# Kernel tuning notes

Measured on AMD Instinct MI355X. Metric: run time of the kernel, lower is better.

The kernel has to match this reference:

```python
"""Hybrid diffusion / flow-matching backbone: DEPTH layers of one shared trunk over a context prefix and latent tokens.
Inputs: x (BATCH, SEQ, D_MODEL) noisy latent tokens on a GRID_W-wide grid; c (BATCH, D_MODEL) conditioning vector;
ctx (BATCH, CTX_LEN, D_MODEL) context tokens; c_ctx (D_MODEL,) learned context modulation vector; per-layer weights stacked on a leading DEPTH axis.
Output: (BATCH, SEQ, D_MODEL) latent stream after the final RMSNorm.
Each layer: adaLN-modulated RMSNorm -> single combined input projection -> four parallel mixers
(FNet 2-D DFT groups, differential attention with 2-D axial rotary, Conformer conv module, multi-scale pooling)
-> per-branch projection to D_MODEL -> per-channel sigmoid-gated sum -> output projection -> gated residual;
then adaLN-modulated RMSNorm -> gated MLP with depthwise conv (ConvGLU) -> gated residual.
Context tokens use the same weights, modulated by c_ctx, and read only context tokens.
"""
import math
import jax
import jax.numpy as jnp
from jax import lax

D_MODEL = 1024
BATCH = 2
SEQ = 8192
DEPTH = 2

GRID_W = 64
CTX_LEN = 256
EPS = 1e-6
F32 = jnp.float32

F_GROUPS = 4
F_GROUP_DIM = D_MODEL // 16
F_WIDTH = F_GROUPS * F_GROUP_DIM
DA_HEADS = 4
DA_QK_DIM = D_MODEL // 16
DA_V_DIM = 2 * DA_QK_DIM
DA_QK_WIDTH = DA_HEADS * 2 * DA_QK_DIM
DA_WIDTH = DA_HEADS * DA_V_DIM
ATT_SCALE = DA_QK_DIM ** -0.5
QBLOCK = 128
ROPE_BASE = 10000.0
CV_WIDTH = D_MODEL // 4
CONV_TAPS = 31
POOL_WINDOWS = (2, 4, 8, 16)
P_GROUP_DIM = D_MODEL // 16
P_WIDTH = len(POOL_WINDOWS) * P_GROUP_DIM
N_BRANCH = 4
D_FF = ((8 * D_MODEL // 3 + 127) // 128) * 128
FFN_TAPS = 3

OFF_F = 0
OFF_Q = OFF_F + F_WIDTH
OFF_K = OFF_Q + DA_QK_WIDTH
OFF_V = OFF_K + DA_QK_WIDTH
OFF_C = OFF_V + DA_WIDTH
OFF_P = OFF_C + 2 * CV_WIDTH
OFF_G = OFF_P + P_WIDTH
IN_WIDTH = OFF_G + N_BRANCH * D_MODEL


def rmsnorm(x, g):
    xf = x.astype(F32)
    y = xf * lax.rsqrt(jnp.mean(xf * xf, axis=-1, keepdims=True) + EPS)
    return (y * g.astype(F32)).astype(x.dtype)


def layernorm(x, g, b):
    xf = x.astype(F32)
    mu = jnp.mean(xf, axis=-1, keepdims=True)
    var = jnp.mean(jnp.square(xf - mu), axis=-1, keepdims=True)
    return ((xf - mu) * lax.rsqrt(var + EPS) * g.astype(F32) + b.astype(F32)).astype(x.dtype)


def dwconv(x, w, b):
    taps = w.shape[0]
    pad = (taps - 1) // 2
    y = lax.conv_general_dilated(x, w[:, None, :].astype(x.dtype), (1,), [(pad, taps - 1 - pad)],
                                 dimension_numbers=('NWC', 'WIO', 'NWC'),
                                 feature_group_count=x.shape[-1])
    return y + b


def axial_tables(rows, dtype):
    nf = DA_QK_DIM // 4
    inv = ROPE_BASE ** (-jnp.arange(nf, dtype=F32) / nf)
    r = jnp.repeat(jnp.arange(rows, dtype=F32), GRID_W)
    col = jnp.tile(jnp.arange(GRID_W, dtype=F32), rows)
    ar = r[:, None] * inv
    ac = col[:, None] * inv
    sh = (rows * GRID_W, 1, 1, nf)
    return (jnp.cos(ar).reshape(sh).astype(dtype), jnp.sin(ar).reshape(sh).astype(dtype),
            jnp.cos(ac).reshape(sh).astype(dtype), jnp.sin(ac).reshape(sh).astype(dtype))


def rot_half(x, cos, sin):
    m = x.shape[-1] // 2
    x1, x2 = x[..., :m], x[..., m:]
    return jnp.concatenate([x1 * cos - x2 * sin, x2 * cos + x1 * sin], axis=-1)


def axial_rope(x, rope):
    cos_r, sin_r, cos_c, sin_c = rope
    n = x.shape[-1] // 2
    return jnp.concatenate([rot_half(x[..., :n], cos_r, sin_r), rot_half(x[..., n:], cos_c, sin_c)], axis=-1)


def diff_attention(q, k, v, lam):
    b, lq = q.shape[0], q.shape[1]
    nb = lq // QBLOCK
    qb = (q * ATT_SCALE).reshape(b, nb, QBLOCK, DA_HEADS, 2, DA_QK_DIM).swapaxes(0, 1)

    def block(qi):
        s = jnp.einsum('bqhmd,bkhmd->bhmqk', qi, k).astype(F32)
        pr = jax.nn.softmax(s, axis=-1)
        w = pr[:, :, 0] - lam * pr[:, :, 1]
        return jnp.einsum('bhqk,bkhd->bqhd', w.astype(v.dtype), v)

    o = lax.map(block, qb)
    return o.swapaxes(0, 1).reshape(b, lq, DA_HEADS, DA_V_DIM)


def fourier_mix(u):
    b, l, _ = u.shape
    ug = u.astype(F32).reshape(b, l, F_GROUPS, F_GROUP_DIM)
    y = jnp.real(jnp.fft.fft2(ug, axes=(1, 3), norm='ortho'))
    return y.reshape(b, l, F_WIDTH).astype(u.dtype)


def conformer_conv(u, dw_w, dw_b, ln_g, ln_b):
    a, gt = jnp.split(u, 2, axis=-1)
    z = a * jax.nn.sigmoid(gt)
    z = dwconv(z, dw_w, dw_b)
    z = layernorm(z, ln_g, ln_b)
    return jax.nn.silu(z)


def multiscale_pool(u, pool_w, pool_scale):
    b, l, _ = u.shape
    uf = u.astype(F32)
    csum = jnp.concatenate([jnp.zeros((b, 1, P_WIDTH), F32), jnp.cumsum(uf, axis=1)], axis=1)
    t = jnp.arange(l)
    means = []
    for g, win in enumerate(POOL_WINDOWS):
        lo = jnp.clip(t - win // 2, 0, l - 1)
        hi = jnp.clip(t + win - win // 2 - 1, 0, l - 1)
        cs = csum[..., g * P_GROUP_DIM:(g + 1) * P_GROUP_DIM]
        cnt = (hi - lo + 1).astype(F32)[None, :, None]
        means.append((cs[:, hi + 1] - cs[:, lo]) / cnt)
    d = (jnp.concatenate(means, axis=-1) - uf).astype(u.dtype)
    d = d.reshape(b, l, len(POOL_WINDOWS), P_GROUP_DIM)
    y = jnp.einsum('blgc,gcd->blgd', d, pool_w).reshape(b, l, P_WIDTH)
    return y * pool_scale


def token_mixer(p, k_ctx, v_ctx, rope, lam, lam_init, subln_g, conv_dw_w, conv_dw_b, conv_ln_g, conv_ln_b,
                pool_w, pool_scale, wo_f, wo_a, wo_c, wo_p, w_out):
    b, l, _ = p.shape
    u_f = p[..., OFF_F:OFF_Q]
    q = p[..., OFF_Q:OFF_K].reshape(b, l, DA_HEADS, 2, DA_QK_DIM)
    k = p[..., OFF_K:OFF_V].reshape(b, l, DA_HEADS, 2, DA_QK_DIM)
    v = p[..., OFF_V:OFF_C].reshape(b, l, DA_HEADS, DA_V_DIM)
    u_c = p[..., OFF_C:OFF_P]
    u_p = p[..., OFF_P:OFF_G]
    gates = jax.nn.sigmoid(p[..., OFF_G:].astype(F32)).astype(p.dtype).reshape(b, l, N_BRANCH, D_MODEL)
    if rope is None:
        keys, vals = k, v
    else:
        q = axial_rope(q, rope)
        keys = jnp.concatenate([k_ctx, axial_rope(k, rope)], axis=1)
        vals = jnp.concatenate([v_ctx, v], axis=1)
    o_a = diff_attention(q, keys, vals, lam)
    o_a = (rmsnorm(o_a, subln_g) * (1.0 - lam_init)).reshape(b, l, DA_WIDTH)
    y = (gates[:, :, 0] * (fourier_mix(u_f) @ wo_f)
         + gates[:, :, 1] * (o_a @ wo_a)
         + gates[:, :, 2] * (conformer_conv(u_c, conv_dw_w, conv_dw_b, conv_ln_g, conv_ln_b) @ wo_c)
         + gates[:, :, 3] * (multiscale_pool(u_p, pool_w, pool_scale) @ wo_p))
    return y @ w_out


def conv_ffn(h, w_up, dw_w, dw_b, w_down):
    val, gt = jnp.split(h @ w_up, 2, axis=-1)
    gt = jax.nn.gelu(dwconv(gt, dw_w, dw_b), approximate=False)
    return (val * gt) @ w_down


def setup_inputs(seed: int = 0) -> dict:
    key = jax.random.key(seed)
    ks = jax.random.split(key, 30)

    def nrm(i, shape, s):
        return jax.random.normal(ks[i], shape, F32) * s

    L, D = DEPTH, D_MODEL
    return {
        "x": nrm(0, (BATCH, SEQ, D), 1.0),
        "c": nrm(1, (BATCH, D), 1.0),
        "ctx": nrm(2, (BATCH, CTX_LEN, D), 1.0),
        "c_ctx": nrm(3, (D,), 1.0),
        "norm1_g": 1.0 + nrm(4, (L, D), 0.02),
        "norm2_g": 1.0 + nrm(5, (L, D), 0.02),
        "ada_w": nrm(6, (L, D, 6 * D), 0.5 * D ** -0.5),
        "ada_b": nrm(7, (L, 6 * D), 0.02),
        "w_in": nrm(8, (L, D, IN_WIDTH), D ** -0.5),
        "lam_q1": nrm(9, (L, DA_QK_DIM), 0.1),
        "lam_k1": nrm(10, (L, DA_QK_DIM), 0.1),
        "lam_q2": nrm(11, (L, DA_QK_DIM), 0.1),
        "lam_k2": nrm(12, (L, DA_QK_DIM), 0.1),
        "subln_g": 1.0 + nrm(13, (L, DA_V_DIM), 0.02),
        "conv_dw_w": nrm(14, (L, CONV_TAPS, CV_WIDTH), CONV_TAPS ** -0.5),
        "conv_dw_b": nrm(15, (L, CV_WIDTH), 0.02),
        "conv_ln_g": 1.0 + nrm(16, (L, CV_WIDTH), 0.02),
        "conv_ln_b": nrm(17, (L, CV_WIDTH), 0.02),
        "pool_w": nrm(18, (L, len(POOL_WINDOWS), P_GROUP_DIM, P_GROUP_DIM), P_GROUP_DIM ** -0.5),
        "pool_scale": 1.0 + nrm(19, (L, P_WIDTH), 0.02),
        "wo_f": nrm(20, (L, F_WIDTH, D), F_WIDTH ** -0.5),
        "wo_a": nrm(21, (L, DA_WIDTH, D), DA_WIDTH ** -0.5),
        "wo_c": nrm(22, (L, CV_WIDTH, D), CV_WIDTH ** -0.5),
        "wo_p": nrm(23, (L, P_WIDTH, D), P_WIDTH ** -0.5),
        "w_out": nrm(24, (L, D, D), D ** -0.5),
        "w_up": nrm(25, (L, D, 2 * D_FF), D ** -0.5),
        "ffn_dw_w": nrm(26, (L, FFN_TAPS, D_FF), FFN_TAPS ** -0.5),
        "ffn_dw_b": nrm(27, (L, D_FF), 0.02),
        "w_down": nrm(28, (L, D_FF, D), D_FF ** -0.5),
        "final_g": 1.0 + nrm(29, (D,), 0.02),
    }


def reference(x, c, ctx, c_ctx, norm1_g, norm2_g, ada_w, ada_b, w_in, lam_q1, lam_k1, lam_q2, lam_k2,
              subln_g, conv_dw_w, conv_dw_b, conv_ln_g, conv_ln_b, pool_w, pool_scale, wo_f, wo_a, wo_c,
              wo_p, w_out, w_up, ffn_dw_w, ffn_dw_b, w_down, final_g):
    b = x.shape[0]
    n_ctx = ctx.shape[1]
    rows = x.shape[1] // GRID_W
    rope = axial_tables(rows, x.dtype)
    for l in range(DEPTH):
        last = l == DEPTH - 1
        lam_init = 0.8 - 0.6 * math.exp(-0.3 * l)
        lam = (jnp.exp(jnp.sum(lam_q1[l].astype(F32) * lam_k1[l].astype(F32)))
               - jnp.exp(jnp.sum(lam_q2[l].astype(F32) * lam_k2[l].astype(F32))) + lam_init)
        mod_x = (jax.nn.silu(c) @ ada_w[l] + ada_b[l])[:, None, :]
        mod_c = (jax.nn.silu(c_ctx) @ ada_w[l] + ada_b[l])[None, None, :]
        sh1, sc1, g1, sh2, sc2, g2 = jnp.split(mod_x, 6, axis=-1)
        csh1, csc1, cg1, csh2, csc2, cg2 = jnp.split(mod_c, 6, axis=-1)

        hc = rmsnorm(ctx, norm1_g[l]) * (1.0 + csc1) + csh1
        if last:
            kv_c = hc @ w_in[l][:, OFF_K:OFF_C]
        else:
            pc = hc @ w_in[l]
            kv_c = pc[..., OFF_K:OFF_C]
        k_c = kv_c[..., :DA_QK_WIDTH].reshape(b, n_ctx, DA_HEADS, 2, DA_QK_DIM)
        v_c = kv_c[..., DA_QK_WIDTH:].reshape(b, n_ctx, DA_HEADS, DA_V_DIM)

        hx = rmsnorm(x, norm1_g[l]) * (1.0 + sc1) + sh1
        x = x + g1 * token_mixer(hx @ w_in[l], k_c, v_c, rope, lam, lam_init, subln_g[l], conv_dw_w[l],
                                 conv_dw_b[l], conv_ln_g[l], conv_ln_b[l], pool_w[l], pool_scale[l],
                                 wo_f[l], wo_a[l], wo_c[l], wo_p[l], w_out[l])
        hx2 = rmsnorm(x, norm2_g[l]) * (1.0 + sc2) + sh2
        x = x + g2 * conv_ffn(hx2, w_up[l], ffn_dw_w[l], ffn_dw_b[l], w_down[l])

        if not last:
            ctx = ctx + cg1 * token_mixer(pc, None, None, None, lam, lam_init, subln_g[l], conv_dw_w[l],
                                          conv_dw_b[l], conv_ln_g[l], conv_ln_b[l], pool_w[l], pool_scale[l],
                                          wo_f[l], wo_a[l], wo_c[l], wo_p[l], w_out[l])
            hc2 = rmsnorm(ctx, norm2_g[l]) * (1.0 + csc2) + csh2
            ctx = ctx + cg2 * conv_ffn(hc2, w_up[l], ffn_dw_w[l], ffn_dw_b[l], w_down[l])
    return rmsnorm(x, final_g)
```

## Files before the change

kernel.hip:

```cpp
#include <hip/hip_runtime.h>
#include <cstdio>
#include <cstdint>

#define LAS __attribute__((address_space(3)))
#define GAS __attribute__((address_space(1)))
typedef unsigned short bf16_t;
typedef short bf16x8 __attribute__((ext_vector_type(8)));
typedef short s16x4 __attribute__((ext_vector_type(4)));
typedef float f32x2 __attribute__((ext_vector_type(2)));
typedef float f32x4 __attribute__((ext_vector_type(4)));
typedef float f32x16 __attribute__((ext_vector_type(16)));
typedef unsigned u32x2 __attribute__((ext_vector_type(2)));
typedef unsigned u32x4 __attribute__((ext_vector_type(4)));

#ifndef ATT_V
#define ATT_V 2
#endif
#ifndef MK_N_LAUNCHES
#define MK_N_LAUNCHES 1
#endif

constexpr int DM = 1024, SEQ = 8192, NBATCH = 2, CTXL = 256;
constexpr int ML = NBATCH * SEQ;
constexpr int MC = NBATCH * CTXL;
constexpr int MT = ML + MC;
constexpr int NIN = 6656, DFF = 2816, KCAT = 1280;
constexpr int KVL = CTXL + SEQ;
constexpr float EPS = 1e-6f;

constexpr size_t MiB = 1u << 20;
constexpr size_t WS_CTL = 0, CTL_ZERO_BYTES = 1 * MiB;
constexpr size_t WS_MOD = 1 * MiB;
constexpr size_t WS_ROPE = WS_MOD + 2 * 3 * 6144 * 4;
constexpr size_t WS_TW = WS_ROPE + 192 * 32 * 4;
constexpr size_t WS_XC = 2 * MiB;
constexpr size_t WS_WA = 4 * MiB;
constexpr size_t WS_WCAT = 17 * MiB;
constexpr size_t WS_WOUT = WS_WCAT + (size_t)1024 * 1280 * 2;
constexpr size_t WS_WUPG = WS_WOUT + (size_t)1024 * 1024 * 2;
constexpr size_t WS_WUPV = WS_WUPG + (size_t)2816 * 1024 * 2;
constexpr size_t WS_WDN = WS_WUPV + (size_t)2816 * 1024 * 2;
constexpr size_t WS_HX = 38 * MiB;
constexpr size_t WS_FA = WS_HX;
constexpr size_t WS_Q = 71 * MiB;
constexpr size_t WS_K = WS_Q + (size_t)MT * 512 * 2;
constexpr size_t WS_V = WS_K + (size_t)MT * 512 * 2;
constexpr size_t WS_Y = 71 * MiB;
constexpr size_t WS_G = 121 * MiB;
constexpr size_t WS_ACAT = 187 * MiB;
constexpr size_t WS_UF = 229 * MiB;
constexpr size_t WS_ZG = WS_UF + (size_t)MT * 256 * 2;
constexpr size_t WS_UP = WS_ZG + (size_t)MT * 256 * 2;
constexpr size_t WS_GT = 71 * MiB;
constexpr size_t WS_H = 162 * MiB;
constexpr size_t WS_END = 256 * MiB;
static_assert(WS_TW + 8192 * 8 <= WS_XC && WS_WDN + (size_t)1024 * 2816 * 2 <= WS_HX && WS_V + (size_t)MT * 512 * 2 <= WS_G && WS_G + (size_t)MT * 4096 <= WS_ACAT, "ws map 1");
static_assert(WS_ACAT + (size_t)MT * 1280 * 2 <= WS_UF && WS_UP + (size_t)MT * 256 * 2 <= WS_END && WS_GT + (size_t)MT * 2816 * 2 <= WS_H && WS_H + (size_t)MT * 2816 * 2 <= WS_END, "ws map 2");
static_assert(WS_HX + (size_t)MT * 1024 * 2 <= WS_Q && (size_t)2 * 4 * 128 * 64 * 64 * 8 <= (size_t)MT * 1024 * 2, "ws map 3");
constexpr int CW_TMO = 0, CW_CODE = 1, CW_BAR = 4096;

constexpr int RING_BYTES = 131072, LDSCTL_OFF = RING_BYTES, MISC_OFF = LDSCTL_OFF + 320, LDS_BYTES = 147456;

typedef __bf16 bf16x2_t __attribute__((ext_vector_type(2)));
__device__ __forceinline__ unsigned cvt2bf(float lo, float hi) { const f32x2 v = {lo, hi}; return __builtin_bit_cast(unsigned, __builtin_convertvector(v, bf16x2_t)); }
template <int M> __device__ __forceinline__ float swz_xor(float v) { return __int_as_float(__builtin_amdgcn_ds_swizzle(__float_as_int(v), (M << 10) | 0x1f)); }
__device__ __forceinline__ float bf2f(unsigned v) { return __uint_as_float(v << 16); }
__device__ __forceinline__ float sigm(float x) { return __builtin_amdgcn_rcpf(1.0f + __builtin_amdgcn_exp2f(x * -1.4426950408889634f)); }
__host__ __device__ __forceinline__ int in_map(int n) {
    if (n < 256) return n;
    if (n < 1280) { const int base = n < 768 ? 256 : 768, r = n - base, comp = r >> 6, p = r & 63, pp = p >> 1, e = p & 1;
        return base + comp * 64 + (pp < 16 ? 0 : 32) + (pp & 15) + 16 * e; }
    if (n < 1792) return n;
    if (n < 2304) { const int r = n - 1792; return 1792 + (r & 1) * 256 + (r >> 1); }
    return n;
}
namespace pg8 {
#define PG8_LAS __attribute__((address_space(3)))
typedef unsigned short bf16_t;
typedef short bf16x8 __attribute__((ext_vector_type(8)));
typedef float f32x4 __attribute__((ext_vector_type(4)));
typedef unsigned u32x4 __attribute__((ext_vector_type(4)));
constexpr int BM = 256, BK = 64, HALF = 128, HTB = HALF * BK * 2  , STAGE_BYTES = 8 * HTB, NXCD = 8, WGM = 8;

__host__ __device__ __forceinline__ int lds_byte(int r, int c) { const int st = (r >> 4) * 2 + (c >> 5), rr = r & 15, cc = c & 31, ob = rr * 64 + cc * 2; return st * 1024 + (ob ^ (((ob >> 9) & 1) << 5)); }
__host__ __device__ __forceinline__ void stage_rc(int b, int& R, int& C) { const int st = b / 1024, sb = b % 1024, swz = sb ^ (((sb >> 9) & 1) << 5); R = (st >> 1) * 16 + swz / 64; C = (st & 1) * 32 + (swz % 64) / 2; }
__host__ __device__ __forceinline__ int perm32(int rho) { const int n = rho >> 4, i = rho & 15; return 8 * (i >> 2) + 4 * n + (i & 3); }

struct Unit { int pm, pn, ko = 0, sl = 0; };
struct Gemm { const bf16_t* A; const bf16_t* Bt; int M, N, K, ld = 0; };

struct StaticOrder {
    int nM, nN, nwg, G, c;
    __host__ __device__ void init(int M, int N, int G_, int c_) { nM = M / BM; nN = N / BM; nwg = nM * nN; G = G_; c = c_; }
    __host__ __device__ bool next(int i, Unit& u) const {
        const long L = (long)i * G + c; if (L >= nwg) return false;
        int wgid = (int)L; { const int q = nwg / NXCD, r = nwg % NXCD, xcd = wgid % NXCD, off = wgid / NXCD; wgid = (xcd < r ? xcd * (q + 1) : r * (q + 1) + (xcd - r) * q) + off; }
        const int nig = WGM * nN, gid = wgid / nig, fm = gid * WGM, gsz = (nM - fm) < WGM ? (nM - fm) : WGM;
        u.pm = fm + ((wgid % nig) % gsz); u.pn = (wgid % nig) / gsz; return true;
    }
    __device__ __forceinline__ void a_ready(const Unit&) const {}
    __device__ __forceinline__ void done(const Unit&) const {}
};
__device__ __forceinline__ unsigned cvt_pk_bf16(float lo, float hi) { return cvt2bf(lo, hi); }
typedef float f32x2 __attribute__((ext_vector_type(2)));
__device__ __forceinline__ f32x2 gelu_pk(f32x2 v) {
    const f32x2 av = __builtin_elementwise_abs(v), d = av * 0.2316418882f + 1.0f;
    f32x2 t; t.x = __builtin_amdgcn_rcpf(d.x); t.y = __builtin_amdgcn_rcpf(d.y);
    f32x2 q = t * 0.5307027145f + (-0.7265760135f); q = q * t + 0.7107068705f; q = q * t + (-0.142248368f); q = q * t + 0.127414796f; q = q * t;
    const f32x2 s = (v * v) * (-0.72134752044f);
    f32x2 e; e.x = __builtin_amdgcn_exp2f(s.x); e.y = __builtin_amdgcn_exp2f(s.y);
    const f32x2 m = v * (q * e), r = v - m;
    f32x2 o; o.x = v.x < 0.f ? m.x : r.x; o.y = v.y < 0.f ? m.y : r.y; return o;
}

typedef unsigned u32x2 __attribute__((ext_vector_type(2)));
__device__ __forceinline__ u32x4 pack8(const f32x4 a, const f32x4 b) { u32x4 w; w.x = cvt_pk_bf16(a[0], a[1]); w.y = cvt_pk_bf16(a[2], a[3]); w.z = cvt_pk_bf16(b[0], b[1]); w.w = cvt_pk_bf16(b[2], b[3]); return w; }

struct EpiIn {
    static constexpr bool PERM = true, AFTER_DRAIN = false, RESCALE = false;
    bf16_t *UF, *ZG, *UP, *Q, *K, *V; unsigned char* G; const float* rope;
    __device__ __forceinline__ void operator()(const f32x4 (&acc)[2][2][4][2], const Unit& u, int wr, int wc, int fr, int fq) const {
        const int pm = u.pm, pn = u.pn; const bool lat = pm < 64; const int R0 = pm * 256;
        const int kv0 = lat ? ((pm >> 5) * 8448 + 256 + ((pm & 31) << 8)) : ((pm - 64) * 8448);
        const int rl = wr * 64 + fr, cl = wc * 32 + 8 * fq;
        if (pn == 0 || pn == 9) {
            bf16_t* dst = (pn == 0 ? UF : UP);
#pragma unroll
            for (int ai = 0; ai < 2; ++ai)
#pragma unroll
                for (int m = 0; m < 4; ++m) { const int rr = ai * 128 + m * 16 + rl;
#pragma unroll
                    for (int bj = 0; bj < 2; ++bj) *(u32x4*)(dst + (size_t)(R0 + rr) * 256 + bj * 128 + cl) = pack8(acc[ai][bj][m][0], acc[ai][bj][m][1]); }
        } else if (pn <= 4) {
            const bool isq = pn <= 2; bf16_t* dst = isq ? Q : K; const int rowbase = isq ? R0 : kv0, colbase = (isq ? pn - 1 : pn - 3) * 256; const float sc = isq ? (ATT_V == 2 ? 0.18033688011112042f : 0.125f) : 1.0f;
#pragma unroll
            for (int ai = 0; ai < 2; ++ai)
#pragma unroll
                for (int m = 0; m < 4; ++m) { const int rr = ai * 128 + m * 16 + rl;
                    f32x4 cs = {1.f, 1.f, 1.f, 1.f}, sn = {0.f, 0.f, 0.f, 0.f};
                    if (lat) { const int t = (R0 & 8191) + rr; const int pos = (wc & 1) ? 128 + (t & 63) : (t >> 6);
                        cs = *(const f32x4*)(rope + pos * 32 + 4 * fq); sn = *(const f32x4*)(rope + pos * 32 + 16 + 4 * fq); }
                    cs = cs * sc; sn = sn * sc;
#pragma unroll
                    for (int bj = 0; bj < 2; ++bj) { const f32x4 a = acc[ai][bj][m][0], b = acc[ai][bj][m][1]; f32x4 oa, ob;
                        oa[0] = a[0] * cs[0] - a[1] * sn[0]; oa[1] = a[1] * cs[0] + a[0] * sn[0]; oa[2] = a[2] * cs[1] - a[3] * sn[1]; oa[3] = a[3] * cs[1] + a[2] * sn[1];
                        ob[0] = b[0] * cs[2] - b[1] * sn[2]; ob[1] = b[1] * cs[2] + b[0] * sn[2]; ob[2] = b[2] * cs[3] - b[3] * sn[3]; ob[3] = b[3] * cs[3] + b[2] * sn[3];
                        *(u32x4*)(dst + (size_t)(rowbase + rr) * 512 + colbase + bj * 128 + cl) = pack8(oa, ob); } }
        } else if (pn <= 6) {
#pragma unroll
            for (int ai = 0; ai < 2; ++ai)
#pragma unroll
                for (int m = 0; m < 4; ++m) { const int rr = ai * 128 + m * 16 + rl;
#pragma unroll
                    for (int bj = 0; bj < 2; ++bj) *(u32x4*)(V + (size_t)(kv0 + rr) * 512 + (pn - 5) * 256 + bj * 128 + cl) = pack8(acc[ai][bj][m][0], acc[ai][bj][m][1]); }
        } else if (pn <= 8) {
#pragma unroll
            for (int ai = 0; ai < 2; ++ai)
#pragma unroll
                for (int m = 0; m < 4; ++m) { const int rr = ai * 128 + m * 16 + rl;
#pragma unroll
                    for (int bj = 0; bj < 2; ++bj) { const f32x4 a = acc[ai][bj][m][0], b = acc[ai][bj][m][1];
                        u32x2 w; w.x = cvt_pk_bf16(a[0] * sigm(a[1]), a[2] * sigm(a[3])); w.y = cvt_pk_bf16(b[0] * sigm(b[1]), b[2] * sigm(b[3]));
                        *(u32x2*)(ZG + (size_t)(R0 + rr) * 256 + (pn - 7) * 128 + bj * 64 + (cl >> 1)) = w; } }
        } else {
#pragma unroll
            for (int ai = 0; ai < 2; ++ai)
#pragma unroll
                for (int m = 0; m < 4; ++m) { const int rr = ai * 128 + m * 16 + rl;
#pragma unroll
                    for (int bj = 0; bj < 2; ++bj) { u32x2 w;
#pragma unroll
                        for (int n = 0; n < 2; ++n) { const f32x4 a = acc[ai][bj][m][n]; unsigned q = 0;
#pragma unroll
                            for (int j = 0; j < 4; ++j) { float s = sigm(a[j]) * 255.0f + 0.5f; s = s < 1.0f ? 1.0f : s; q |= ((unsigned)s) << (8 * j); }
                            if (n == 0) w.x = q; else w.y = q; }
                        *(u32x2*)(G + (size_t)(R0 + rr) * 4096 + (pn - 10) * 256 + bj * 128 + cl) = w; } }
        }
    }
};

struct EpiBf {
    static constexpr bool PERM = true, AFTER_DRAIN = false, RESCALE = false;
    bf16_t* O; int ldc;
    __device__ __forceinline__ void operator()(const f32x4 (&acc)[2][2][4][2], const Unit& u, int wr, int wc, int fr, int fq) const {
        const int row0 = u.pm * 256 + wr * 64 + fr, col0 = u.pn * 256 + wc * 32 + 8 * fq;
#pragma unroll
        for (int ai = 0; ai < 2; ++ai)
#pragma unroll
            for (int m = 0; m < 4; ++m)
#pragma unroll
                for (int bj = 0; bj < 2; ++bj) *(u32x4*)(O + (size_t)(row0 + ai * 128 + m * 16) * ldc + col0 + bj * 128) = pack8(acc[ai][bj][m][0], acc[ai][bj][m][1]);
    }
};

struct EpiRes {
    static constexpr bool PERM = true, AFTER_DRAIN = false, RESCALE = false;
    const float* base_f32; const bf16_t* base_bf; const float* base_ctx; bf16_t* out_bf; float* out_ctx; const float* mod; int goff;
    __device__ __forceinline__ void operator()(const f32x4 (&acc)[2][2][4][2], const Unit& u, int wr, int wc, int fr, int fq) const {
        const int pm = u.pm; const bool lat = pm < 64; const int mrow = lat ? (pm >> 5) : 2;
        const int col0 = u.pn * 256 + wc * 32 + 8 * fq;
        f32x4 gv[2][2];
#pragma unroll
        for (int bj = 0; bj < 2; ++bj)
#pragma unroll
            for (int n = 0; n < 2; ++n) gv[bj][n] = *(const f32x4*)(mod + mrow * 6144 + goff + col0 + bj * 128 + 4 * n);
#pragma unroll
        for (int ai = 0; ai < 2; ++ai)
#pragma unroll
            for (int m = 0; m < 4; ++m) { const size_t ro = (size_t)((lat ? pm : pm - 64) * 256 + ai * 128 + wr * 64 + m * 16 + fr) * 1024 + col0;
#pragma unroll
                for (int bj = 0; bj < 2; ++bj) { const size_t off = ro + bj * 128; f32x4 b0, b1;
                    if (!lat) { b0 = *(const f32x4*)(base_ctx + off); b1 = *(const f32x4*)(base_ctx + off + 4); }
                    else if (base_f32) { b0 = *(const f32x4*)(base_f32 + off); b1 = *(const f32x4*)(base_f32 + off + 4); }
                    else { const u32x4 w = *(const u32x4*)(base_bf + off);
                        b0 = (f32x4){__uint_as_float(w.x << 16), __uint_as_float(w.x & 0xffff0000u), __uint_as_float(w.y << 16), __uint_as_float(w.y & 0xffff0000u)};
                        b1 = (f32x4){__uint_as_float(w.z << 16), __uint_as_float(w.z & 0xffff0000u), __uint_as_float(w.w << 16), __uint_as_float(w.w & 0xffff0000u)}; }
                    const f32x4 o0 = b0 + gv[bj][0] * acc[ai][bj][m][0], o1 = b1 + gv[bj][1] * acc[ai][bj][m][1];
                    if (lat) *(u32x4*)(out_bf + off) = pack8(o0, o1); else { *(f32x4*)(out_ctx + off) = o0; *(f32x4*)(out_ctx + off + 4) = o1; } } }
    }
};

struct EpiVal {
    static constexpr bool PERM = true, AFTER_DRAIN = false, RESCALE = false;
    const bf16_t* GT; bf16_t* H; const float* dww; const float* dwb;
    __device__ __forceinline__ void operator()(const f32x4 (&acc)[2][2][4][2], const Unit& u, int wr, int wc, int fr, int fq) const {
        const int pm = u.pm; const bool lat = pm < 64; const int R0 = pm * 256, t0 = lat ? (R0 & 8191) : 0, L = lat ? 8192 : 256;
        const int rl = wr * 64 + fr;
#pragma unroll
        for (int bj = 0; bj < 2; ++bj) { const int col = u.pn * 256 + bj * 128 + wc * 32 + 8 * fq;
            f32x4 w0[2], w1[2], w2[2], bb[2];
#pragma unroll
            for (int n = 0; n < 2; ++n) { w0[n] = *(const f32x4*)(dww + col + 4 * n); w1[n] = *(const f32x4*)(dww + 2816 + col + 4 * n); w2[n] = *(const f32x4*)(dww + 5632 + col + 4 * n); bb[n] = *(const f32x4*)(dwb + col + 4 * n); }
#pragma unroll
            for (int ai = 0; ai < 2; ++ai) {
#pragma unroll
              for (int mh = 0; mh < 4; mh += 2) {
                u32x4 gm[4], g0[4], gq[4];
#pragma unroll
                for (int m = mh; m < mh + 2; ++m) { const int rr = ai * 128 + m * 16 + rl, t = t0 + rr; const bf16_t* gp = GT + (size_t)(R0 + rr) * 2816 + col;
                    gm[m] = (u32x4){0u, 0u, 0u, 0u}; gq[m] = (u32x4){0u, 0u, 0u, 0u}; g0[m] = *(const u32x4*)gp;
                    if (t > 0) gm[m] = *(const u32x4*)(gp - 2816);
                    if (t < L - 1) gq[m] = *(const u32x4*)(gp + 2816); }
                asm volatile("" ::: "memory");
#pragma unroll
                for (int m = mh; m < mh + 2; ++m) { const int rr = ai * 128 + m * 16 + rl;
                    f32x4 o[2];
#pragma unroll
                    for (int n = 0; n < 2; ++n) { f32x4 c;
#pragma unroll
                        for (int j = 0; j < 4; ++j) { const int e = 4 * n + j; const unsigned wm = gm[m][e >> 1], wz = g0[m][e >> 1], wp = gq[m][e >> 1];
                            const float xm = (e & 1) ? __uint_as_float(wm & 0xffff0000u) : __uint_as_float(wm << 16), xz = (e & 1) ? __uint_as_float(wz & 0xffff0000u) : __uint_as_float(wz << 16),
                                        xp = (e & 1) ? __uint_as_float(wp & 0xffff0000u) : __uint_as_float(wp << 16);
                            c[j] = w0[n][j] * xm + w1[n][j] * xz + w2[n][j] * xp + bb[n][j]; }
                        const f32x2 ga = gelu_pk((f32x2){c[0], c[1]}), gb = gelu_pk((f32x2){c[2], c[3]});
                        const f32x4 v = acc[ai][bj][m][n]; o[n] = (f32x4){v[0] * ga.x, v[1] * ga.y, v[2] * gb.x, v[3] * gb.y}; }
                    *(u32x4*)(H + (size_t)(R0 + rr) * 2816 + col) = pack8(o[0], o[1]); }
                asm volatile("" ::: "memory");
              }
            }
        }
    }
};

struct EpiBranch {
    static constexpr bool PERM = true, AFTER_DRAIN = false, RESCALE = true;
    const unsigned char* G; bf16_t* Y;
    __device__ __forceinline__ void rescale(f32x4 (&acc)[2][2][4][2], const Unit& u, int t, int wr, int wc, int fr, int fq) const {
        const int bp = (t == 4) ? 0 : (t == 12) ? 1 : 2;
        const __amdgpu_buffer_rsrc_t rs = __builtin_amdgcn_make_buffer_rsrc((void*)G, 0, MT * 4096, 0x00020000);
        const int voff = (u.pm * 256 + wr * 64 + fr) * 4096 + u.pn * 256 + wc * 32 + 8 * fq;
        u32x2 p[2][4][2], q[2][4][2];
#pragma unroll
        for (int ai = 0; ai < 2; ++ai)
#pragma unroll
            for (int m = 0; m < 4; ++m)
#pragma unroll
                for (int bj = 0; bj < 2; ++bj) { const int so = (ai * 128 + m * 16) * 4096 + bj * 128 + bp * 1024;
                    p[ai][m][bj] = __builtin_bit_cast(u32x2, __builtin_amdgcn_raw_buffer_load_b64(rs, voff, so, 0)); q[ai][m][bj] = __builtin_bit_cast(u32x2, __builtin_amdgcn_raw_buffer_load_b64(rs, voff, so + 1024, 0)); }
        asm volatile("" ::: "memory");
#pragma unroll
        for (int ai = 0; ai < 2; ++ai)
#pragma unroll
            for (int m = 0; m < 4; ++m)
#pragma unroll
                for (int bj = 0; bj < 2; ++bj)
#pragma unroll
                    for (int n = 0; n < 2; ++n) { const unsigned pw = n ? p[ai][m][bj].y : p[ai][m][bj].x, qw = n ? q[ai][m][bj].y : q[ai][m][bj].x;
#pragma unroll
                        for (int j = 0; j < 4; ++j) acc[ai][bj][m][n][j] *= (float)((pw >> (8 * j)) & 255u) * __builtin_amdgcn_rcpf((float)((qw >> (8 * j)) & 255u)); }
        asm volatile("" ::: "memory");
    }
    __device__ __forceinline__ void operator()(const f32x4 (&acc)[2][2][4][2], const Unit& u, int wr, int wc, int fr, int fq) const {
        const int row0 = u.pm * 256 + wr * 64 + fr, col0 = u.pn * 256 + wc * 32 + 8 * fq;
#pragma unroll
        for (int ai = 0; ai < 2; ++ai)
#pragma unroll
            for (int m = 0; m < 4; ++m)
#pragma unroll
                for (int bj = 0; bj < 2; ++bj) { const size_t r = (size_t)(row0 + ai * 128 + m * 16); const u32x2 p = *(const u32x2*)(G + r * 4096 + 3072 + col0 + bj * 128);
                    f32x4 o[2];
#pragma unroll
                    for (int n = 0; n < 2; ++n) { const unsigned pw = n ? p.y : p.x;
#pragma unroll
                        for (int j = 0; j < 4; ++j) o[n][j] = acc[ai][bj][m][n][j] * ((float)((pw >> (8 * j)) & 255u) * (1.0f / 255.0f)); }
                    *(u32x4*)(Y + r * 1024 + col0 + bj * 128) = pack8(o[0], o[1]); }
    }
};


struct SplitKOrder {
    int nsl, ksl, G, c;
    __device__ __forceinline__ bool next(int i, Unit& u) const { const int L = i * G + c; if (L >= 8 * nsl) return false; u.pm = (L >> 2) & 1; u.pn = L & 3; u.sl = L >> 3; u.ko = u.sl * ksl; return true; }
    __device__ __forceinline__ void a_ready(const Unit&) const {}
    __device__ __forceinline__ void done(const Unit&) const {}
};
struct EpiSlab {
    static constexpr bool PERM = false, AFTER_DRAIN = false, RESCALE = false;
    float* slab;
    __device__ __forceinline__ void operator()(const f32x4 (&acc)[2][2][4][2], const Unit& u, int wr, int wc, int fr, int fq) const {
        float* o = slab + (size_t)u.sl * 512 * 1024 + (size_t)(u.pm * 256 + wr * 64 + fr) * 1024 + u.pn * 256 + wc * 32 + 4 * fq;
#pragma unroll
        for (int ai = 0; ai < 2; ++ai)
#pragma unroll
            for (int m = 0; m < 4; ++m)
#pragma unroll
                for (int bj = 0; bj < 2; ++bj)
#pragma unroll
                    for (int n = 0; n < 2; ++n) *(f32x4*)(o + (size_t)(ai * 128 + m * 16) * 1024 + bj * 128 + n * 16) = acc[ai][bj][m][n];
    }
};

struct BranchSliceOrder {
    int G, c;
    __device__ __forceinline__ bool next(int i, Unit& u) const { const int L = i * G + c; if (L >= 40) return false; u.pm = (L >> 2) & 1; u.pn = L & 3; u.sl = L >> 3; u.ko = u.sl * 256; return true; }
    __device__ __forceinline__ void a_ready(const Unit&) const {}
    __device__ __forceinline__ void done(const Unit&) const {}
};
template <class Epi, class Sched, bool ALIGN_EPI = false, bool SP2 = false>
__device__ __forceinline__ void gemm_phase(PG8_LAS unsigned char* lds, const Gemm g, const Sched& S, const Epi& E, const int tid) {
    const int wid = __builtin_amdgcn_readfirstlane(tid >> 6), lane = tid & 63, wr = wid >> 2, wc = wid & 3, fr = lane & 15, fq = lane >> 4;
    const int K = g.ld ? g.ld : g.K  , nt = g.K / BK;
    unsigned voffA[2], voffB[2];
#pragma unroll
    for (int i = 0; i < 2; ++i) { int R, C; stage_rc(tid * 16 + i * 8192, R, C); const int Rb = Epi::PERM ? ((R & ~31) + perm32(R & 31)) : R;
        voffA[i] = (unsigned)(R * K + C) * 2u; voffB[i] = (unsigned)(Rb * K + C) * 2u; }
    const size_t kstep = (size_t)(BK * 2);
    const size_t hstep = (size_t)HALF * K * 2;
    const size_t tstep = 2 * hstep;
    const unsigned ldsw = (unsigned)wid * 1024u;
    const int aoff = lds_byte(wr * 64 + fr, fq * 8), boff = lds_byte(wc * 32 + fr, fq * 8);
#define PG8_SA(b, h) (((b) * 2 + (h)) * HTB)
#define PG8_SB(b, h) ((4 + (b) * 2 + (h)) * HTB)
#define PG8_STAGE(bufoff, gbase, voff) do { _Pragma("unroll") for (int _i = 0; _i < 2; ++_i) \
        __builtin_amdgcn_global_load_lds((const unsigned*)((const char*)(gbase) + (voff)[_i]), (PG8_LAS unsigned*)(lds + (bufoff) + ldsw + _i * 8192), 16, 0, 0); } while (0)
#define PG8_LDA(dst, b, h) do { _Pragma("unroll") for (int m = 0; m < 4; ++m) _Pragma("unroll") for (int k = 0; k < 2; ++k) dst[m][k] = *(const PG8_LAS bf16x8*)(lds + PG8_SA(b, h) + aoff + m * 2048 + k * 1024); } while (0)
#define PG8_LDB(dst, b, h) do { _Pragma("unroll") for (int n = 0; n < 2; ++n) _Pragma("unroll") for (int k = 0; k < 2; ++k) dst[n][k] = *(const PG8_LAS bf16x8*)(lds + PG8_SB(b, h) + boff + n * 2048 + k * 1024); } while (0)
#define PG8_MMA(ai, bj, At, Bt) do { __builtin_amdgcn_s_setprio(1); _Pragma("unroll") for (int m = 0; m < 4; ++m) _Pragma("unroll") for (int n = 0; n < 2; ++n) _Pragma("unroll") for (int k = 0; k < 2; ++k) \
        acc[ai][bj][m][n] = __builtin_amdgcn_mfma_f32_16x16x32_bf16(Bt[n][k], At[m][k], acc[ai][bj][m][n], 0, 0, 0); __builtin_amdgcn_s_setprio(0); } while (0)
#define PG8_WAIT_V(n) asm volatile("s_waitcnt vmcnt(" #n ")" ::: "memory")
#define PG8_WAIT_L(n) asm volatile("s_waitcnt lgkmcnt(" #n ")" ::: "memory")
#define PG8_BAR __builtin_amdgcn_s_barrier()
#define PG8_SCHED __builtin_amdgcn_sched_barrier(0)
    Unit cur, nxt; int ui = 0;
    if (!S.next(0, cur)) return;
    f32x4 acc[2][2][4][2];
#pragma unroll
    for (int a = 0; a < 2; ++a)
#pragma unroll
        for (int b = 0; b < 2; ++b)
#pragma unroll
            for (int m = 0; m < 4; ++m)
#pragma unroll
                for (int n = 0; n < 2; ++n) acc[a][b][m][n] = (f32x4){0.f, 0.f, 0.f, 0.f};
    bf16x8 At[4][2], B0[2][2], B1[2][2];
    const char* cA = (const char*)g.A + (size_t)cur.pm * tstep + (size_t)cur.ko * 2; const char* cB = (const char*)g.Bt + (size_t)cur.pn * tstep + (size_t)cur.ko * 2;
    S.a_ready(cur);
    if constexpr (SP2) {
        PG8_STAGE(PG8_SB(0, 0), cB, voffB); PG8_STAGE(PG8_SB(0, 1), cB + hstep, voffB); PG8_STAGE(PG8_SA(0, 0), cA, voffA); PG8_STAGE(PG8_SA(0, 1), cA + hstep, voffA);
        if (wr == 1) PG8_BAR;
        PG8_WAIT_V(2); PG8_BAR;
        PG8_STAGE(PG8_SB(1, 0), cB + kstep, voffB); PG8_STAGE(PG8_SA(1, 0), cA + kstep, voffA); PG8_STAGE(PG8_SB(1, 1), cB + hstep + kstep, voffB);
        PG8_WAIT_V(6); PG8_BAR;
    } else {
        PG8_STAGE(PG8_SB(0, 0), cB, voffB); PG8_STAGE(PG8_SA(0, 0), cA, voffA); PG8_STAGE(PG8_SB(0, 1), cB + hstep, voffB); PG8_STAGE(PG8_SA(0, 1), cA + hstep, voffA);
        if (wr == 1) PG8_BAR;
        PG8_WAIT_V(4); PG8_BAR;
        PG8_STAGE(PG8_SB(1, 0), cB + kstep, voffB); PG8_STAGE(PG8_SA(1, 0), cA + kstep, voffA); PG8_STAGE(PG8_SB(1, 1), cB + hstep + kstep, voffB);
        PG8_WAIT_V(6); PG8_BAR;
    }
    for (;;) {
        const bool has_next = S.next(ui + 1, nxt);
        const char* nA = has_next ? (const char*)g.A + (size_t)nxt.pm * tstep + (size_t)nxt.ko * 2 : cA; const char* nB = has_next ? (const char*)g.Bt + (size_t)nxt.pn * tstep + (size_t)nxt.ko * 2 : cB;
        for (int t = 0; t < nt; t += 2) {
            if constexpr (Epi::RESCALE) { if (t == 4 || t == 12 || t == 16) E.rescale(acc, cur, t, wr, wc, fr, fq); }
            const bool last = (t == nt - 2);
            const char* a1 = cA + (size_t)(t + 1) * kstep;
            const char* a2 = last ? nA : cA + (size_t)(t + 2) * kstep; const char* b2 = last ? nB : cB + (size_t)(t + 2) * kstep;
            const char* a3 = a2 + kstep; const char* b3 = b2 + kstep;
            if (last && has_next) S.a_ready(nxt);
            if constexpr (SP2) {
            PG8_LDB(B0, 0, 0); PG8_LDB(B1, 0, 1); PG8_SCHED; PG8_LDA(At, 0, 0); PG8_STAGE(PG8_SA(1, 1), a1 + hstep, voffA);
            PG8_WAIT_V(8); PG8_WAIT_L(0); PG8_BAR; PG8_MMA(0, 0, At, B0); PG8_MMA(0, 1, At, B1); PG8_BAR; PG8_SCHED;
            PG8_LDA(At, 0, 1); PG8_STAGE(PG8_SB(0, 0), b2, voffB); PG8_STAGE(PG8_SB(0, 1), b2 + hstep, voffB); PG8_STAGE(PG8_SA(0, 0), a2, voffA);
            PG8_WAIT_V(8); PG8_WAIT_L(0); PG8_BAR; PG8_MMA(1, 0, At, B0); PG8_MMA(1, 1, At, B1); PG8_BAR; PG8_SCHED;
            PG8_LDB(B0, 1, 0); PG8_LDB(B1, 1, 1); PG8_SCHED; PG8_LDA(At, 1, 0); PG8_STAGE(PG8_SA(0, 1), a2 + hstep, voffA);
            PG8_WAIT_V(8); PG8_WAIT_L(0); PG8_BAR; PG8_MMA(0, 0, At, B0); PG8_MMA(0, 1, At, B1); PG8_BAR; PG8_SCHED;
            PG8_LDA(At, 1, 1); PG8_STAGE(PG8_SB(1, 0), b3, voffB); PG8_STAGE(PG8_SB(1, 1), b3 + hstep, voffB); PG8_STAGE(PG8_SA(1, 0), a3, voffA);
            PG8_WAIT_V(8); PG8_WAIT_L(0); PG8_BAR; PG8_MMA(1, 0, At, B0); PG8_MMA(1, 1, At, B1); PG8_BAR; PG8_SCHED;
            } else {
            PG8_LDB(B0, 0, 0); PG8_SCHED; PG8_LDA(At, 0, 0); PG8_STAGE(PG8_SA(1, 1), a1 + hstep, voffA);
            PG8_WAIT_L(8); PG8_BAR; PG8_WAIT_L(0); PG8_MMA(0, 0, At, B0); PG8_BAR; PG8_SCHED;
            PG8_LDB(B1, 0, 1); PG8_STAGE(PG8_SB(0, 0), b2, voffB);
            PG8_BAR; PG8_WAIT_L(0); PG8_MMA(0, 1, At, B1); PG8_BAR;
            PG8_LDA(At, 0, 1); PG8_STAGE(PG8_SA(0, 0), a2, voffA);
            PG8_BAR; PG8_WAIT_L(0); PG8_MMA(1, 0, At, B0); PG8_BAR; PG8_SCHED;
            PG8_STAGE(PG8_SB(0, 1), b2 + hstep, voffB);
            PG8_WAIT_V(6); PG8_BAR; PG8_MMA(1, 1, At, B1); PG8_BAR;
            PG8_LDB(B0, 1, 0); PG8_SCHED; PG8_LDA(At, 1, 0); PG8_STAGE(PG8_SA(0, 1), a2 + hstep, voffA);
            PG8_WAIT_L(8); PG8_BAR; PG8_WAIT_L(0); PG8_MMA(0, 0, At, B0); PG8_BAR; PG8_SCHED;
            PG8_LDB(B1, 1, 1); PG8_STAGE(PG8_SB(1, 0), b3, voffB);
            PG8_BAR; PG8_WAIT_L(0); PG8_MMA(0, 1, At, B1); PG8_BAR;
            PG8_LDA(At, 1, 1); PG8_STAGE(PG8_SA(1, 0), a3, voffA);
            PG8_BAR; PG8_WAIT_L(0); PG8_MMA(1, 0, At, B0); PG8_BAR; PG8_SCHED;
            PG8_STAGE(PG8_SB(1, 1), b3 + hstep, voffB);
            PG8_WAIT_V(6); PG8_BAR; PG8_MMA(1, 1, At, B1); PG8_BAR;
            }
        }
        if constexpr (ALIGN_EPI) { if (wr == 0) PG8_BAR; }
        if constexpr (!Epi::AFTER_DRAIN) { E(acc, cur, wr, wc, fr, fq); S.done(cur); }
        if (!has_next) break;
#pragma unroll
        for (int a = 0; a < 2; ++a)
#pragma unroll
            for (int b = 0; b < 2; ++b)
#pragma unroll
                for (int m = 0; m < 4; ++m)
#pragma unroll
                    for (int n = 0; n < 2; ++n) acc[a][b][m][n] = (f32x4){0.f, 0.f, 0.f, 0.f};
        cur = nxt; cA = nA; cB = nB; ++ui;
        if constexpr (ALIGN_EPI) { if (wr == 1) PG8_BAR; }
    }
    PG8_WAIT_V(0);
    if constexpr (!ALIGN_EPI) { if (wr == 0) PG8_BAR; }
    PG8_BAR;
    if constexpr (Epi::AFTER_DRAIN) { E.fused(acc, cur, wr, wc, fr, fq, lds, wid, lane); S.done(cur); }
#undef PG8_SA
#undef PG8_SB
#undef PG8_STAGE
#undef PG8_LDA
#undef PG8_LDB
#undef PG8_MMA
#undef PG8_WAIT_V
#undef PG8_WAIT_L
#undef PG8_BAR
#undef PG8_SCHED
}
}
namespace att {
constexpr int NW = 8, QBLK = 32, KVBLK = 64, LDQ = 512, LDO = KCAT;
constexpr int SHM_V = 16384, SHM_K = 16384, SHM_ATTN = 3 * SHM_V + 2 * SHM_K + NW * 64 * 4;
constexpr float THR = 8.f;
#ifndef ATT_SDEPTH
#define ATT_SDEPTH 1
#endif
constexpr int SDEPTH = ATT_SDEPTH;
#define KSWZ(row, colB) ((row) * 256 + ((colB) ^ (((row) & 7) << 4)))
#define SBAR() __builtin_amdgcn_sched_barrier(0)
__device__ __forceinline__ int crow(int r, int hi) { return (r & 3) + 8 * (r >> 2) + 4 * hi; }
__device__ __forceinline__ unsigned cvtpk(float lo, float hi) { return cvt2bf(lo, hi); }

__device__ __forceinline__ void partialSM(f32x16& p0, f32x16& p1, float& m_reg, float& mn, float& alpha) {
  constexpr float C = 1.4426950408889634f;
  float pmax = p0[0];
#pragma unroll
  for (int r = 1; r < 16; ++r) pmax = fmaxf(pmax, p0[r]);
#pragma unroll
  for (int r = 0; r < 16; ++r) pmax = fmaxf(pmax, p1[r]);
  { auto rr = __builtin_amdgcn_permlane32_swap(__float_as_uint(pmax), __float_as_uint(pmax), false, false);
    pmax = fmaxf(__uint_as_float(rr[0]), __uint_as_float(rr[1])); }
  if (__builtin_expect(__all(pmax - m_reg <= THR), 1)) { mn = m_reg; alpha = 1.f; }
  else { mn = fmaxf(m_reg, pmax); alpha = __builtin_amdgcn_exp2f((m_reg - mn) * C); m_reg = mn; }
  const float mnC = -mn * C;
#pragma unroll
  for (int r = 0; r < 16; ++r) p0[r] = fmaf(p0[r], C, mnC);
#pragma unroll
  for (int r = 0; r < 16; ++r) p1[r] = fmaf(p1[r], C, mnC);
#pragma unroll
  for (int r = 0; r < 16; ++r) p0[r] = __builtin_amdgcn_exp2f(p0[r]);
}
__device__ __forceinline__ void finishSM(f32x16& p0, f32x16& p1, float alpha, float& l_reg, bf16x8& pa0, bf16x8& pa1, bf16x8& pa2, bf16x8& pa3) {
#pragma unroll
  for (int r = 0; r < 16; ++r) p1[r] = __builtin_amdgcn_exp2f(p1[r]);
  float ps = 0;
#pragma unroll
  for (int r = 0; r < 16; ++r) ps += p0[r];
#pragma unroll
  for (int r = 0; r < 16; ++r) ps += p1[r];
  { auto rr = __builtin_amdgcn_permlane32_swap(__float_as_uint(ps), __float_as_uint(ps), false, false);
    ps = __uint_as_float(rr[0]) + __uint_as_float(rr[1]); }
  l_reg = l_reg * alpha + ps;
#define PK4(P, BASE, OUT) do { unsigned a0 = cvtpk(P[BASE + 0], P[BASE + 1]), a1 = cvtpk(P[BASE + 2], P[BASE + 3]);   \
    unsigned b0 = cvtpk(P[BASE + 4], P[BASE + 5]), b1 = cvtpk(P[BASE + 6], P[BASE + 7]);                              \
    auto r0 = __builtin_amdgcn_permlane32_swap(a0, b0, false, false); auto r1 = __builtin_amdgcn_permlane32_swap(a1, b1, false, false); \
    u32x4 w = {r0[0], r1[0], r0[1], r1[1]}; OUT = *reinterpret_cast<bf16x8*>(&w); } while (0)
  PK4(p0, 0, pa0); PK4(p0, 8, pa1); PK4(p1, 0, pa2); PK4(p1, 8, pa3);
#undef PK4
}
__device__ __forceinline__ void qkt(f32x16& p0, f32x16& p1, const char* Ks, const bf16x8* qr, int r32, int hi, int kcol) {
  p0 = f32x16{}; p1 = f32x16{};
#pragma unroll
  for (int d0 = 0; d0 < 4; ++d0) { const int cb = kcol + (d0 * 16 + hi * 8) * 2;
    const bf16x8 b0 = *reinterpret_cast<const bf16x8*>(Ks + KSWZ(r32, cb));
    const bf16x8 b1 = *reinterpret_cast<const bf16x8*>(Ks + KSWZ(32 + r32, cb));
    p0 = __builtin_amdgcn_mfma_f32_32x32x16_bf16(b0, qr[d0], p0, 0, 0, 0);
    p1 = __builtin_amdgcn_mfma_f32_32x32x16_bf16(b1, qr[d0], p1, 0, 0, 0); }
}
__device__ __forceinline__ int v_st(int k, int c) { const int kk = (k & ~0xC) | ((k & 4) << 1) | ((k & 8) >> 1); return ((kk >> 3) * 4 + (c >> 5)) * 512 + ((kk & 7) * 32 + (c & 31)) * 2; }
__device__ __forceinline__ int v_rd_base(int lane) { return ((lane & 3) << 3) | (((lane >> 2) & 3) << 6) | (((lane >> 4) & 1) << 5) | (((lane >> 5) & 1) << 8); }
constexpr int v_rd_off(int d0, int ks, int half) { return d0 * 512 + ks * 4096 + half * 2048; }
template <int OFF> __device__ __forceinline__ s16x4 tr_read(int vb) {
  s16x4 r; asm volatile("ds_read_b64_tr_b16 %0, %1 offset:%2" : "=&v"(r) : "v"(vb), "i"(OFF) : "memory"); return r;
}
template <int D0> __device__ __forceinline__ void pv_one(f32x16& od, int vb, bf16x8 pa0, bf16x8 pa1, bf16x8 pa2, bf16x8 pa3) {
  const s16x4 l0 = tr_read<v_rd_off(D0, 0, 0)>(vb), h0 = tr_read<v_rd_off(D0, 0, 1)>(vb), l1 = tr_read<v_rd_off(D0, 1, 0)>(vb), h1 = tr_read<v_rd_off(D0, 1, 1)>(vb);
  const s16x4 l2 = tr_read<v_rd_off(D0, 2, 0)>(vb), h2 = tr_read<v_rd_off(D0, 2, 1)>(vb), l3 = tr_read<v_rd_off(D0, 3, 0)>(vb), h3 = tr_read<v_rd_off(D0, 3, 1)>(vb);
  asm volatile("s_waitcnt lgkmcnt(0)" ::: "memory"); SBAR();
#define PK(L, H) (bf16x8){L[0], L[1], L[2], L[3], H[0], H[1], H[2], H[3]}
  od = __builtin_amdgcn_mfma_f32_32x32x16_bf16(pa0, PK(l0, h0), od, 0, 0, 0);
  od = __builtin_amdgcn_mfma_f32_32x32x16_bf16(pa1, PK(l1, h1), od, 0, 0, 0);
  od = __builtin_amdgcn_mfma_f32_32x32x16_bf16(pa2, PK(l2, h2), od, 0, 0, 0);
  od = __builtin_amdgcn_mfma_f32_32x32x16_bf16(pa3, PK(l3, h3), od, 0, 0, 0);
#undef PK
}
__device__ __forceinline__ void pv_d0(f32x16* o, int vb, bf16x8 pa0, bf16x8 pa1, bf16x8 pa2, bf16x8 pa3) {
  pv_one<0>(o[0], vb, pa0, pa1, pa2, pa3); pv_one<1>(o[1], vb, pa0, pa1, pa2, pa3); pv_one<2>(o[2], vb, pa0, pa1, pa2, pa3); pv_one<3>(o[3], vb, pa0, pa1, pa2, pa3);
}

template <int VAR>
__device__ __forceinline__ void attn_unit(const bf16_t* __restrict__ Qb, const bf16_t* __restrict__ Kh, const bf16_t* __restrict__ Vh, int nkeys,
                                          bf16_t* __restrict__ Ob, float lam, float osc, const float* __restrict__ sg, char* lds, const int tid) {
  const int wid = __builtin_amdgcn_readfirstlane(tid >> 6), lane = tid & 63, r32 = lane & 31, hi = lane >> 5;
  const int comp = wid >> 2, qw = wid & 3, kcol = comp * 128;
  char* K_lds = lds; char* V_lds = lds + 2 * SHM_K;
  float* ws = (float*)(lds + 2 * SHM_K + 3 * SHM_V) + wid * 64; float* li_l = ws; float* al_l = ws + 32;
  float m_reg = -1e30f, l_reg = 0; f32x16 o[4] = {}; bf16x8 qr[4];
  const bf16_t* Qw = Qb + (long)(qw * QBLK + r32) * LDQ + comp * 64 + hi * 8;
#pragma unroll
  for (int d0 = 0; d0 < 4; ++d0) qr[d0] = *reinterpret_cast<const bf16x8*>(Qw + d0 * 16);
  const int sr = tid >> 4, sc = (tid & 15) * 8, vst0 = v_st(sr, sc), vst1 = v_st(32 + sr, sc);
  const int vb0 = (int)(uintptr_t)V_lds + v_rd_base(lane);
  bf16x8 sk0 = {}, sk1 = {}, sv0 = {}, sv1 = {};
#define LOADK(t) do { if constexpr (!(VAR & 8)) { sk0 = *reinterpret_cast<const bf16x8*>(&Kh[(long)((t) * KVBLK + sr) * LDQ + sc]); sk1 = *reinterpret_cast<const bf16x8*>(&Kh[(long)((t) * KVBLK + 32 + sr) * LDQ + sc]); } } while (0)
#define LOADV(t) do { if constexpr (!(VAR & 8)) { sv0 = *reinterpret_cast<const bf16x8*>(&Vh[(long)((t) * KVBLK + sr) * LDQ + sc]); sv1 = *reinterpret_cast<const bf16x8*>(&Vh[(long)((t) * KVBLK + 32 + sr) * LDQ + sc]); } } while (0)
#define WRITEK(slot) do { if constexpr (!(VAR & 8)) { *(bf16x8*)(K_lds + (slot) * SHM_K + KSWZ(sr, sc * 2)) = sk0; *(bf16x8*)(K_lds + (slot) * SHM_K + KSWZ(32 + sr, sc * 2)) = sk1; } } while (0)
#define WRITEV(off) do { if constexpr (!(VAR & 8)) { *(bf16x8*)(V_lds + (off) + vst0) = sv0; *(bf16x8*)(V_lds + (off) + vst1) = sv1; } } while (0)
#define VMW() asm volatile("s_waitcnt vmcnt(0)" ::: "memory")
#define QKT(P0, P1, KS) do { if constexpr (VAR & 4) { P0 = f32x16{}; P1 = f32x16{}; asm volatile("" : "+v"(P0), "+v"(P1)); } else qkt(P0, P1, KS, qr, r32, hi, kcol); } while (0)
#define PSM(P0, P1, MN, AL) do { if constexpr (VAR & 1) { MN = m_reg; AL = 1.f; asm volatile("" : "+v"(P0), "+v"(P1)); } else partialSM(P0, P1, m_reg, MN, AL); } while (0)
#define FSM(P0, P1, AL) do { if constexpr (VAR & 1) { asm volatile("" : "+v"(P0), "+v"(P1)); pa0 = __builtin_bit_cast(bf16x8, (f32x4){P0[0], P0[1], P0[2], P0[3]}); pa1 = __builtin_bit_cast(bf16x8, (f32x4){P0[4], P0[5], P0[6], P0[7]}); pa2 = __builtin_bit_cast(bf16x8, (f32x4){P1[0], P1[1], P1[2], P1[3]}); pa3 = __builtin_bit_cast(bf16x8, (f32x4){P1[4], P1[5], P1[6], P1[7]}); } else finishSM(P0, P1, AL, l_reg, pa0, pa1, pa2, pa3); } while (0)
#define PV(OFF) do { if constexpr (VAR & 2) { asm volatile("" : "+v"(pa0), "+v"(pa1), "+v"(pa2), "+v"(pa3)); } else pv_d0(o, vb0 + (OFF), pa0, pa1, pa2, pa3); } while (0)
#define RESC(a) do { if (__any((a) < 1.f)) { if (hi == 0) al_l[r32] = (a); asm volatile("s_waitcnt lgkmcnt(0)" ::: "memory"); \
    _Pragma("unroll") for (int d = 0; d < 4; ++d) _Pragma("unroll") for (int r = 0; r < 16; ++r) o[d][r] *= al_l[crow(r, hi)]; } } while (0)
  f32x16 pA0, pA1, pB0, pB1; float mnA, mnB, alA, alB; bf16x8 pa0, pa1, pa2, pa3; const int NT = nkeys / KVBLK;
  LOADK(0); VMW(); WRITEK(0); LOADK(1); LOADV(0);
  __syncthreads();
  if (comp == 1) __syncthreads();
  VMW(); WRITEK(1); WRITEV(0);
  SBAR(); QKT(pA0, pA1, K_lds); SBAR();
  __syncthreads();
  LOADK(2); LOADV(1); SBAR();
  PSM(pA0, pA1, mnA, alA);
  __syncthreads();
  int va = 0, vb = SHM_V, vc = 2 * SHM_V;
  for (int j = 1; j + 1 < NT; j += 2) {
    VMW(); WRITEK(0); WRITEV(vb);
    SBAR(); QKT(pB0, pB1, K_lds + SHM_K);
    FSM(pA0, pA1, alA); SBAR();
    __syncthreads();
    LOADK(j + 2); LOADV(j + 1); SBAR();
    PV(va); PSM(pB0, pB1, mnB, alB);
    RESC(alB);
    __syncthreads();
    VMW(); WRITEK(1); WRITEV(vc);
    SBAR(); QKT(pA0, pA1, K_lds);
    FSM(pB0, pB1, alB); SBAR();
    __syncthreads();
    if (j + 3 < NT) LOADK(j + 3);
    LOADV(j + 2); SBAR();
    PV(vb); PSM(pA0, pA1, mnA, alA);
    RESC(alA);
    __syncthreads();
    { const int t = va; va = vc; vc = vb; vb = t; }
  }
  VMW(); WRITEV(vb);
  SBAR(); QKT(pB0, pB1, K_lds + SHM_K);
  FSM(pA0, pA1, alA); SBAR();
  __syncthreads();
  PV(va); PSM(pB0, pB1, mnB, alB);
  RESC(alB);
  __syncthreads();
  FSM(pB0, pB1, alB); SBAR();
  PV(vb);
  if (comp == 0) __syncthreads();
  if (hi == 0) li_l[r32] = l_reg; asm volatile("s_waitcnt lgkmcnt(0)" ::: "memory");
  float rli[16];
#pragma unroll
  for (int r = 0; r < 16; ++r) rli[r] = __builtin_amdgcn_rcpf(li_l[crow(r, hi)]);
  __syncthreads();
  float* XO = (float*)lds + qw * (32 * 128);
  if (comp == 1) {
#pragma unroll
    for (int r = 0; r < 16; ++r)
#pragma unroll
      for (int d0 = 0; d0 < 4; ++d0) XO[crow(r, hi) * 128 + d0 * 32 + r32] = o[d0][r] * rli[r];
  }
  __syncthreads();
  if (comp == 0) {
    float ss[16];
#pragma unroll
    for (int r = 0; r < 16; ++r) { float s = 0.f;
#pragma unroll
      for (int d0 = 0; d0 < 4; ++d0) { const float v = o[d0][r] * rli[r] - lam * XO[crow(r, hi) * 128 + d0 * 32 + r32]; o[d0][r] = v; s += v * v; }
      ss[r] = s; }
#pragma unroll
    for (int r = 0; r < 16; ++r) { float s = ss[r]; s += swz_xor<1>(s); s += swz_xor<2>(s); s += swz_xor<4>(s); s += swz_xor<8>(s); s += swz_xor<16>(s);
      ss[r] = osc / sqrtf(s * (1.0f / 128.0f) + EPS); }
    float gam[4];
#pragma unroll
    for (int d0 = 0; d0 < 4; ++d0) gam[d0] = sg[d0 * 32 + r32];
    asm volatile("s_waitcnt lgkmcnt(0)" ::: "memory");
    bf16_t* stg = (bf16_t*)XO;
#pragma unroll
    for (int r = 0; r < 16; ++r)
#pragma unroll
      for (int d0 = 0; d0 < 4; ++d0) stg[crow(r, hi) * 128 + d0 * 32 + r32] = (bf16_t)(cvtpk(o[d0][r] * ss[r] * gam[d0], 0.f) & 0xffffu);
    asm volatile("s_waitcnt lgkmcnt(0)" ::: "memory");
#pragma unroll
    for (int i = 0; i < 8; ++i) { const int row = i * 4 + (lane >> 4), ch = lane & 15; const u32x4 v = *(const u32x4*)(stg + row * 128 + ch * 8);
      if constexpr (VAR & 16) { asm volatile("" :: "v"(v.x), "v"(v.y), "v"(v.z), "v"(v.w)); } else *(u32x4*)(Ob + (long)(qw * QBLK + row) * LDO + ch * 8) = v; }
  }
  __syncthreads();
#undef LOADK
#undef LOADV
#undef WRITEK
#undef WRITEV
#undef VMW
#undef QKT
#undef PSM
#undef FSM
#undef PV
#undef RESC
}
#undef KSWZ
#undef SBAR
}
namespace att2 {
using att::crow; using att::v_st; using att::v_rd_base; using att::v_rd_off;
constexpr int NW = 8, QBLK = 32, KVBLK = 64, LDQ = 512, LDO = KCAT, SHM_K = 16384, SHM_V = 16384;
constexpr float THRL = 8.0f;
#ifndef ATT_STAGGER
#define ATT_STAGGER 1
#endif
typedef short v4i16_t __attribute__((ext_vector_type(4)));
typedef __attribute__((address_space(3))) const char* lds_cptr;
typedef __attribute__((address_space(3))) char* lds_ptr;
#define SBAR() __builtin_amdgcn_sched_barrier(0)
#define KSWZ(row, colB) ((row) * 256 + ((colB) ^ (((row) & 7) << 4)))
__device__ __forceinline__ s16x4 vtr(lds_cptr p) { return __builtin_bit_cast(s16x4, __builtin_amdgcn_ds_read_tr16_b64_v4i16((__attribute__((address_space(3))) v4i16_t*)p)); }
__device__ __forceinline__ bf16x8 ldk(lds_cptr p) { return *(const __attribute__((address_space(3))) bf16x8*)p; }
#define MF(D, A, B, C) do { if constexpr (VAR & 4) { asm volatile("" : "+v"(D)); } else D = __builtin_amdgcn_mfma_f32_32x32x16_bf16(A, B, C, 0, 0, 0); } while (0)
#define VF(L, H) (bf16x8){L[0], L[1], L[2], L[3], H[0], H[1], H[2], H[3]}

__device__ __forceinline__ int vkey(int g) { const int s_ = g >> 5, kk = ((s_ >> 2) << 3) | ((g >> 2) & 7); return (kk & ~0xC) | ((kk & 4) << 1) | ((kk & 8) >> 1); }
template <int VAR>
__device__ __forceinline__ void attn_unit(const bf16_t* __restrict__ Qb, const bf16_t* __restrict__ Kh, const bf16_t* __restrict__ Vh, int nkeys,
                                          bf16_t* __restrict__ Ob, float lam, float osc, const float* __restrict__ sg, char* lds, const int tid) {
  const int wid = __builtin_amdgcn_readfirstlane(tid >> 6), lane = tid & 63, r32 = lane & 31, hi = lane >> 5;
  const int comp = wid >> 2, qw = wid & 3, kcol = comp * 128;
  const lds_ptr L3 = (lds_ptr)(unsigned)(uintptr_t)lds;
  float* ws = (float*)(lds + 3 * SHM_K + 3 * SHM_V) + wid * 64; float* li_l = ws; float* al_l = ws + 32;
  float mhat = 0.f, l_reg = 0.f; f32x16 o[4] = {}; bf16x8 qr[4]; f32x16 negm = {};
  const bf16_t* Qw = Qb + (long)(qw * QBLK + r32) * LDQ + comp * 64 + hi * 8;
#pragma unroll
  for (int d0 = 0; d0 < 4; ++d0) qr[d0] = *reinterpret_cast<const bf16x8*>(Qw + d0 * 16);
  const int sr = tid >> 4, sc = (tid & 15) * 8;
  const int kr0 = 4 * wid + (lane >> 4), kr1 = kr0 + 32;
  const bf16_t* ksrc0 = Kh + (long)kr0 * LDQ + (((lane & 15) ^ (kr0 & 7)) << 3); const bf16_t* ksrc1 = Kh + (long)kr1 * LDQ + (((lane & 15) ^ (kr1 & 7)) << 3);
  const int g0_ = 64 * wid + lane, g1_ = g0_ + 512;
  const int vk0 = vkey(g0_), vk1 = vkey(g1_);
  const bf16_t* vsrc0 = Vh + (long)vk0 * LDQ + ((g0_ >> 5) & 3) * 32 + (g0_ & 3) * 8; const bf16_t* vsrc1 = Vh + (long)vk1 * LDQ + ((g1_ >> 5) & 3) * 32 + (g1_ & 3) * 8;
  const unsigned kd0 = (unsigned)(uintptr_t)lds + wid * 1024, kd1 = kd0 + 8192, vd0 = (unsigned)(uintptr_t)lds + 3 * SHM_K + wid * 1024, vd1 = vd0 + 8192;
  lds_cptr kq[4];
#pragma unroll
  for (int d0 = 0; d0 < 4; ++d0) kq[d0] = L3 + r32 * 256 + ((kcol + d0 * 32 + hi * 16) ^ ((r32 & 7) << 4));
  const lds_cptr vp0 = L3 + 3 * SHM_K + v_rd_base(lane);
#define GLDS(src, dst) __builtin_amdgcn_global_load_lds((const unsigned*)(src), (__attribute__((address_space(3))) unsigned*)(dst), 16, 0, 0)
#define DMAK(t, slot) do { if constexpr (!(VAR & 8)) { GLDS(ksrc0 + (long)(t) * KVBLK * LDQ, (unsigned)__builtin_amdgcn_readfirstlane(kd0 + (slot) * SHM_K)); GLDS(ksrc1 + (long)(t) * KVBLK * LDQ, (unsigned)__builtin_amdgcn_readfirstlane(kd1 + (slot) * SHM_K)); } } while (0)
#define DMAV(t, off) do { if constexpr (!(VAR & 8)) { GLDS(vsrc0 + (long)(t) * KVBLK * LDQ, (unsigned)__builtin_amdgcn_readfirstlane(vd0 + (off))); GLDS(vsrc1 + (long)(t) * KVBLK * LDQ, (unsigned)__builtin_amdgcn_readfirstlane(vd1 + (off))); } } while (0)
#ifndef ATT_PRIO
#define ATT_PRIO 1
#endif
#define PRIO(x) do { if (ATT_PRIO == 1) __builtin_amdgcn_s_setprio(x); } while (0)
#define PRIO1(x) do { if (ATT_PRIO == 2) __builtin_amdgcn_s_setprio(x); } while (0)
#define VMW() asm volatile("s_waitcnt vmcnt(0)" ::: "memory")
#define BARW(n) do { asm volatile("s_waitcnt vmcnt(" #n ") lgkmcnt(0)" ::: "memory"); if constexpr (!(VAR & 32)) __builtin_amdgcn_s_barrier(); asm volatile("" ::: "memory"); } while (0)
  f32x16 pA0, pA1, pB0, pB1; u32x4 pw0 = {}, pw1 = {}, pw2 = {}, pw3 = {}; const int NT = nkeys / KVBLK; bool resc = false;
#define KF(KOFF, d0, half) ldk(kq[d0] + (KOFF) + 8192 * (half))
#define PKA(P, B, A0, A1) do { if constexpr (!(VAR & 1)) { A0 = cvt2bf(P[B + 0], P[B + 1]); A1 = cvt2bf(P[B + 2], P[B + 3]); sacc += P[B + 0]; sacc += P[B + 1]; sacc += P[B + 2]; sacc += P[B + 3]; } } while (0)
#define PKB(P, B, A0, A1, PW) do { if constexpr (!(VAR & 1)) { const unsigned b0_ = cvt2bf(P[B + 4], P[B + 5]), b1_ = cvt2bf(P[B + 6], P[B + 7]); \
    auto r0_ = __builtin_amdgcn_permlane32_swap(A0, b0_, false, false); auto r1_ = __builtin_amdgcn_permlane32_swap(A1, b1_, false, false); \
    PW = (u32x4){r0_[0], r1_[0], r0_[1], r1_[1]}; sacc += P[B + 4]; sacc += P[B + 5]; sacc += P[B + 6]; sacc += P[B + 7]; } } while (0)
#define H1(C0, C1, P0, P1, KOFF, FIN) do { \
    float sacc = 0.f; unsigned a0_ = 0, a1_ = 0; \
    bf16x8 f0 = KF(KOFF, 0, 0), f1 = KF(KOFF, 0, 1), f2 = KF(KOFF, 1, 0); SBAR(); \
    MF(C0, f0, qr[0], negm); { f0 = KF(KOFF, 1, 1); if (FIN) PKA(P0, 0, a0_, a1_); } SBAR(); \
    MF(C1, f1, qr[0], negm); { f1 = KF(KOFF, 2, 0); if (FIN) PKB(P0, 0, a0_, a1_, pw0); } SBAR(); \
    MF(C0, f2, qr[1], C0);   { f2 = KF(KOFF, 2, 1); if (FIN) PKA(P0, 8, a0_, a1_); } SBAR(); \
    MF(C1, f0, qr[1], C1);   { f0 = KF(KOFF, 3, 0); if (FIN) PKB(P0, 8, a0_, a1_, pw1); } SBAR(); \
    MF(C0, f1, qr[2], C0);   { f1 = KF(KOFF, 3, 1); if (FIN) PKA(P1, 0, a0_, a1_); } SBAR(); \
    MF(C1, f2, qr[2], C1);   { if (FIN) PKB(P1, 0, a0_, a1_, pw2); } SBAR(); \
    MF(C0, f0, qr[3], C0);   { if (FIN) PKA(P1, 8, a0_, a1_); } SBAR(); \
    MF(C1, f1, qr[3], C1);   { if (FIN) PKB(P1, 8, a0_, a1_, pw3); } SBAR(); \
    if (FIN) { auto rr_ = __builtin_amdgcn_permlane32_swap(__float_as_uint(sacc), __float_as_uint(sacc), false, false); l_reg += __uint_as_float(rr_[0]) + __uint_as_float(rr_[1]); } \
  } while (0)
#define VRD(VOFF, ks, d0, LO, HI) do { LO = vtr(vp0 + (VOFF) + v_rd_off(d0, ks, 0)); HI = vtr(vp0 + (VOFF) + v_rd_off(d0, ks, 1)); } while (0)
#define PAF(k) __builtin_bit_cast(bf16x8, pw##k)
#define MX3(a, b, c) ((VAR & 2) ? (a) : fmaxf(fmaxf((a), (b)), (c)))
#define EX(X, i) do { if constexpr (!(VAR & 2)) X[i] = __builtin_amdgcn_exp2f(X[i]); } while (0)
#define PIN2(X, Y) asm volatile("" : "+v"(X), "+v"(Y))
#define H2(C0, C1, VOFF, DOPV, FIRST) do { \
    s16x4 l0, h0, l1, h1, l2, h2; float ma, mb, rm; \
    if (DOPV) { VRD(VOFF, 0, 0, l0, h0); VRD(VOFF, 0, 1, l1, h1); VRD(VOFF, 0, 2, l2, h2); } SBAR(); \
    if (DOPV) { MF(o[0], PAF(0), VF(l0, h0), o[0]); VRD(VOFF, 0, 3, l0, h0); } ma = MX3(C0[0], C0[1], C1[0]); mb = MX3(C0[2], C0[3], C1[1]); ma = MX3(ma, C1[2], C1[3]); mb = MX3(mb, C0[4], C0[5]); SBAR(); \
    if (DOPV) { MF(o[1], PAF(0), VF(l1, h1), o[1]); VRD(VOFF, 1, 0, l1, h1); } ma = MX3(ma, C0[6], C0[7]); mb = MX3(mb, C1[4], C1[5]); ma = MX3(ma, C1[6], C1[7]); mb = MX3(mb, C0[8], C0[9]); SBAR(); \
    if (DOPV) { MF(o[2], PAF(0), VF(l2, h2), o[2]); VRD(VOFF, 1, 1, l2, h2); } ma = MX3(ma, C0[10], C0[11]); mb = MX3(mb, C1[8], C1[9]); ma = MX3(ma, C1[10], C1[11]); mb = MX3(mb, C0[12], C0[13]); SBAR(); \
    if (DOPV) { MF(o[3], PAF(0), VF(l0, h0), o[3]); VRD(VOFF, 1, 2, l0, h0); } ma = MX3(ma, C0[14], C0[15]); mb = MX3(mb, C1[12], C1[13]); ma = MX3(ma, C1[14], C1[15]); rm = fmaxf(ma, mb); SBAR(); \
    if (DOPV) { MF(o[0], PAF(1), VF(l1, h1), o[0]); VRD(VOFF, 1, 3, l1, h1); } \
    { auto rr_ = __builtin_amdgcn_permlane32_swap(__float_as_uint(rm), __float_as_uint(rm), false, false); rm = fmaxf(__uint_as_float(rr_[0]), __uint_as_float(rr_[1])); } SBAR(); \
    resc = false; \
    if (FIRST || __builtin_expect(__any(rm > THRL), 0)) { const float dl = FIRST ? rm : fmaxf(rm, 0.f); mhat += dl; \
      _Pragma("unroll") for (int r = 0; r < 16; ++r) { C0[r] -= dl; C1[r] -= dl; } \
      _Pragma("unroll") for (int r = 0; r < 16; ++r) negm[r] = -mhat; \
      if (!(FIRST)) { const float f = __builtin_amdgcn_exp2f(-dl); l_reg *= f; if (hi == 0) al_l[r32] = f; resc = true; } } \
    SBAR(); \
    if (DOPV) { MF(o[1], PAF(1), VF(l2, h2), o[1]); VRD(VOFF, 2, 0, l2, h2); } EX(C0, 0); EX(C0, 1); EX(C0, 2); PIN2(C0, C1); SBAR(); \
    if (DOPV) { MF(o[2], PAF(1), VF(l0, h0), o[2]); VRD(VOFF, 2, 1, l0, h0); } EX(C0, 3); EX(C0, 4); EX(C0, 5); PIN2(C0, C1); SBAR(); \
    if (DOPV) { MF(o[3], PAF(1), VF(l1, h1), o[3]); VRD(VOFF, 2, 2, l1, h1); } EX(C0, 6); EX(C0, 7); EX(C0, 8); PIN2(C0, C1); SBAR(); \
    if (DOPV) { MF(o[0], PAF(2), VF(l2, h2), o[0]); VRD(VOFF, 2, 3, l2, h2); } EX(C0, 9); EX(C0, 10); EX(C0, 11); PIN2(C0, C1); SBAR(); \
    if (DOPV) { MF(o[1], PAF(2), VF(l0, h0), o[1]); VRD(VOFF, 3, 0, l0, h0); } EX(C0, 12); EX(C0, 13); EX(C0, 14); PIN2(C0, C1); SBAR(); \
    if (DOPV) { MF(o[2], PAF(2), VF(l1, h1), o[2]); VRD(VOFF, 3, 1, l1, h1); } EX(C0, 15); EX(C1, 0); EX(C1, 1); PIN2(C0, C1); SBAR(); \
    if (DOPV) { MF(o[3], PAF(2), VF(l2, h2), o[3]); VRD(VOFF, 3, 2, l2, h2); } EX(C1, 2); EX(C1, 3); EX(C1, 4); PIN2(C0, C1); SBAR(); \
    if (DOPV) { MF(o[0], PAF(3), VF(l0, h0), o[0]); VRD(VOFF, 3, 3, l0, h0); } EX(C1, 5); EX(C1, 6); EX(C1, 7); PIN2(C0, C1); SBAR(); \
    if (DOPV) { MF(o[1], PAF(3), VF(l1, h1), o[1]); } EX(C1, 8); EX(C1, 9); EX(C1, 10); PIN2(C0, C1); SBAR(); \
    if (DOPV) { MF(o[2], PAF(3), VF(l2, h2), o[2]); } EX(C1, 11); EX(C1, 12); EX(C1, 13); PIN2(C0, C1); SBAR(); \
    if (DOPV) { MF(o[3], PAF(3), VF(l0, h0), o[3]); } EX(C1, 14); EX(C1, 15); PIN2(C0, C1); SBAR(); \
    if (resc) { asm volatile("s_waitcnt lgkmcnt(0)" ::: "memory"); \
      _Pragma("unroll") for (int d = 0; d < 4; ++d) _Pragma("unroll") for (int r = 0; r < 16; ++r) o[d][r] *= al_l[crow(r, hi)]; } \
  } while (0)
#define PVONLY(VOFF) do { _Pragma("unroll") for (int ks = 0; ks < 4; ++ks) _Pragma("unroll") for (int d0 = 0; d0 < 4; ++d0) { s16x4 l_, h_; VRD(VOFF, ks, d0, l_, h_); \
      const bf16x8 pa_ = ks == 0 ? PAF(0) : ks == 1 ? PAF(1) : ks == 2 ? PAF(2) : PAF(3); MF(o[d0], pa_, VF(l_, h_), o[d0]); } } while (0)

  DMAK(0, 0); DMAK(1, 1); DMAV(0, 0);
  BARW(0);
  if (ATT_STAGGER && comp == 1) __builtin_amdgcn_s_barrier();
  H1(pA0, pA1, pB0, pB1, 0, false);
  BARW(0);
  DMAK(2, 2); DMAV(1, SHM_V); SBAR();
  H2(pA0, pA1, 0, false, true);
  BARW(4);
  int va = 0, vb = SHM_V, vc = 2 * SHM_V;
  for (int j = 1; j + 1 < NT; j += 2) {
    PRIO1(1); H1(pB0, pB1, pA0, pA1, vb, true); PRIO1(0);
    BARW(0);
    DMAK(j + 2, va >> 14); DMAV(j + 1, vc); SBAR();
    PRIO(1); H2(pB0, pB1, va, true, false); PRIO(0);
    BARW(4);
    PRIO1(1); H1(pA0, pA1, pB0, pB1, vc, true); PRIO1(0);
    BARW(0);
    if (j + 3 < NT) DMAK(j + 3, vb >> 14);
    DMAV(j + 2, va); SBAR();
    PRIO(1); H2(pA0, pA1, vb, true, false); PRIO(0);
    BARW(4);
    { const int t = va; va = vc; vc = vb; vb = t; }
  }
  H1(pB0, pB1, pA0, pA1, vb, true);
  BARW(0);
  H2(pB0, pB1, va, true, false);
  BARW(0);
  { float sacc = 0.f; unsigned a0_ = 0, a1_ = 0;
    PKA(pB0, 0, a0_, a1_); PKB(pB0, 0, a0_, a1_, pw0); PKA(pB0, 8, a0_, a1_); PKB(pB0, 8, a0_, a1_, pw1); PKA(pB1, 0, a0_, a1_); PKB(pB1, 0, a0_, a1_, pw2); PKA(pB1, 8, a0_, a1_); PKB(pB1, 8, a0_, a1_, pw3);
    auto rr_ = __builtin_amdgcn_permlane32_swap(__float_as_uint(sacc), __float_as_uint(sacc), false, false); l_reg += __uint_as_float(rr_[0]) + __uint_as_float(rr_[1]); }
  SBAR(); PVONLY(vb);
  if (ATT_STAGGER && comp == 0) { asm volatile("s_waitcnt lgkmcnt(0)" ::: "memory"); __builtin_amdgcn_s_barrier(); }
  if (hi == 0) li_l[r32] = l_reg; asm volatile("s_waitcnt lgkmcnt(0)" ::: "memory");
  float rli[16];
#pragma unroll
  for (int r = 0; r < 16; ++r) rli[r] = __builtin_amdgcn_rcpf(li_l[crow(r, hi)]);
  __syncthreads();
  float* XO = (float*)lds + qw * (32 * 128);
  if (comp == 1) {
#pragma unroll
    for (int r = 0; r < 16; ++r)
#pragma unroll
      for (int d0 = 0; d0 < 4; ++d0) XO[crow(r, hi) * 128 + d0 * 32 + r32] = o[d0][r] * rli[r];
  }
  __syncthreads();
  if (comp == 0) {
    float ss[16];
#pragma unroll
    for (int r = 0; r < 16; ++r) { float s = 0.f;
#pragma unroll
      for (int d0 = 0; d0 < 4; ++d0) { const float v = o[d0][r] * rli[r] - lam * XO[crow(r, hi) * 128 + d0 * 32 + r32]; o[d0][r] = v; s += v * v; }
      ss[r] = s; }
#pragma unroll
    for (int r = 0; r < 16; ++r) { float s = ss[r]; s += swz_xor<1>(s); s += swz_xor<2>(s); s += swz_xor<4>(s); s += swz_xor<8>(s); s += swz_xor<16>(s);
      ss[r] = osc / sqrtf(s * (1.0f / 128.0f) + EPS); }
    float gam[4];
#pragma unroll
    for (int d0 = 0; d0 < 4; ++d0) gam[d0] = sg[d0 * 32 + r32];
    asm volatile("s_waitcnt lgkmcnt(0)" ::: "memory");
    bf16_t* stg = (bf16_t*)XO;
#pragma unroll
    for (int r = 0; r < 16; ++r)
#pragma unroll
      for (int d0 = 0; d0 < 4; ++d0) stg[crow(r, hi) * 128 + d0 * 32 + r32] = (bf16_t)(cvt2bf(o[d0][r] * ss[r] * gam[d0], 0.f) & 0xffffu);
    asm volatile("s_waitcnt lgkmcnt(0)" ::: "memory");
#pragma unroll
    for (int i = 0; i < 8; ++i) { const int row = i * 4 + (lane >> 4), ch = lane & 15; const u32x4 v = *(const u32x4*)(stg + row * 128 + ch * 8);
      if constexpr (VAR & 16) { asm volatile("" :: "v"(v.x), "v"(v.y), "v"(v.z), "v"(v.w)); } else *(u32x4*)(Ob + (long)(qw * QBLK + row) * LDO + ch * 8) = v; }
  }
  __syncthreads();
#undef GLDS
#undef DMAK
#undef DMAV
#undef VMW
#undef PRIO
#undef PRIO1
#undef BARW
#undef KF
#undef PKA
#undef PKB
#undef H1
#undef VRD
#undef PAF
#undef MX3
#undef EX
#undef PIN2
#undef H2
#undef PVONLY
}
#undef SBAR
#undef KSWZ
#undef MF
#undef VF
}
typedef GAS unsigned gu32;
#define RLX_AGENT __ATOMIC_RELAXED, __HIP_MEMORY_SCOPE_AGENT
constexpr int PT_OFF = LDSCTL_OFF + 1024;
__device__ __forceinline__ unsigned long long ldptr(volatile LAS unsigned long long* PT, int i) {
    const unsigned long long v = PT[i];
    const unsigned lo = __builtin_amdgcn_readfirstlane((unsigned)v), hi = __builtin_amdgcn_readfirstlane((unsigned)(v >> 32));
    return ((unsigned long long)hi << 32) | lo;
}
#define XB_TMO      128
#define XB_XCNT(j)  (256  + 64 * (j))
#define XB_XSUB(j)  (1280 + 64 * (j))
#define XB_XGEN(j)  (2304 + 64 * (j))
#define XB_TOP      3328
#define XB_TOPGEN   3392
#define XCD_BAR_WORDS 3456
#define XB_SPIN_CAP (1u << 18)

__device__ __forceinline__ unsigned xb_ld(unsigned* p)              { return __hip_atomic_load(p, __ATOMIC_RELAXED, __HIP_MEMORY_SCOPE_AGENT); }
__device__ __forceinline__ unsigned xb_add(unsigned* p, unsigned v) { return __hip_atomic_fetch_add(p, v, __ATOMIC_RELAXED, __HIP_MEMORY_SCOPE_AGENT); }
__device__ __forceinline__ unsigned xb_xcc_id() { return (unsigned)__builtin_amdgcn_s_getreg((3 << 11) | 20) & 0xFu; }
#define XB_SPIN(cond, bar) do { unsigned _sp = 0; while (cond) { __builtin_amdgcn_s_sleep(1); \
    if ((++_sp & 255u) == 0u) { if (xb_ld(&(bar)[XB_TMO])) break; if (_sp > XB_SPIN_CAP) { atomicAdd(&(bar)[XB_TMO], 1u); break; } } } } while (0)

struct XcdBarrier {
    unsigned* bar; unsigned x;
    volatile LAS unsigned* st;
};

__device__ __forceinline__ XcdBarrier xcd_barrier_post(unsigned* bar, volatile LAS unsigned* st) {
    XcdBarrier b; b.bar = bar; b.x = xb_xcc_id(); b.st = st;
    if (threadIdx.x == 0) (void)xb_add(&bar[XB_XCNT(b.x)], 1u);
    return b;
}
__device__ __forceinline__ void xcd_barrier_complete(unsigned* bar, unsigned x, unsigned& nloc, unsigned& nx) {
    const unsigned G = gridDim.x * gridDim.y * gridDim.z;
    unsigned sum, cnt, mine, sp = 0u;
    for (;;) {
        sum = 0u; cnt = 0u; mine = 0u;
#pragma unroll
        for (unsigned j = 0; j < 16; ++j) { const unsigned c = xb_ld(&bar[XB_XCNT(j)]); sum += c; cnt += (c > 0u) ? 1u : 0u; mine = (j == x) ? c : mine; }
        if (sum == G) break;
        __builtin_amdgcn_s_sleep(1);
        if ((++sp & 255u) == 0u) { if (xb_ld(&bar[XB_TMO])) break; if (sp > XB_SPIN_CAP) { atomicAdd(&bar[XB_TMO], 1u); break; } }
    }
    nloc = mine > 0u ? mine : 1u; nx = cnt > 0u ? cnt : 1u;
}

__device__ __forceinline__ void xcd_barrier(const XcdBarrier& b) {
    asm volatile("s_waitcnt vmcnt(0)" ::: "memory");
    __syncthreads();
    if (threadIdx.x == 0) {
        unsigned* bar = b.bar;
        __builtin_amdgcn_s_waitcnt(0);
        unsigned nloc = b.st[0], nx = b.st[1];
        if (nloc == 0u) { xcd_barrier_complete(bar, b.x, nloc, nx); b.st[0] = nloc; b.st[1] = nx; }
        const unsigned old = xb_add(&bar[XB_XSUB(b.x)], 1u);
        const unsigned gen = old / nloc;
        if (old + 1u == (gen + 1u) * nloc) {
            __builtin_amdgcn_fence(__ATOMIC_RELEASE, "agent");
            asm volatile("s_waitcnt vmcnt(0)" ::: "memory");
            const unsigned og = xb_add(&bar[XB_TOP], 1u);
            const unsigned tg = og / nx;
            if (og + 1u == (tg + 1u) * nx) xb_add(&bar[XB_TOPGEN], 1u);
            else XB_SPIN(xb_ld(&bar[XB_TOPGEN]) == tg, bar);
            __builtin_amdgcn_fence(__ATOMIC_ACQUIRE, "agent");
            xb_add(&bar[XB_XGEN(b.x)], 1u);
            asm volatile("s_waitcnt vmcnt(0)" ::: "memory");
        } else {
            XB_SPIN(xb_ld(&bar[XB_XGEN(b.x)]) == gen, bar);
            __builtin_amdgcn_fence(__ATOMIC_ACQUIRE, "agent");
            asm volatile("s_waitcnt vmcnt(0)" ::: "memory");
        }
    }
    __syncthreads();
}
__device__ __forceinline__ float wave_sum(float v) {
    v += swz_xor<1>(v); v += swz_xor<2>(v); v += swz_xor<4>(v); v += swz_xor<8>(v); v += swz_xor<16>(v);
    auto rr = __builtin_amdgcn_permlane32_swap(__float_as_uint(v), __float_as_uint(v), false, false);
    return __uint_as_float(rr[0]) + __uint_as_float(rr[1]);
}
__device__ __forceinline__ unsigned pk2(float lo, float hi) { return cvt2bf(lo, hi); }

template <int MAP  >
__device__ __forceinline__ void transpose_item(const float* W, int Nsrc, int coff, bf16_t* WT, int ldw, int koff, int nblk, LAS float* scr, int item, int lane) {
    const int kb = item / nblk, nb = item % nblk, k0 = 64 * kb, n0 = 32 * nb;
    const int nd = n0 + (lane & 31); const int scol = MAP ? in_map(nd) : nd + coff;
    float wv[32];
#pragma unroll
    for (int i = 0; i < 32; ++i) wv[i] = W[(size_t)(k0 + 2 * i + (lane >> 5)) * Nsrc + scol];
#pragma unroll
    for (int i = 0; i < 32; ++i) scr[(2 * i + (lane >> 5)) * 33 + (lane & 31)] = wv[i];
    asm volatile("s_waitcnt lgkmcnt(0)" ::: "memory");
    const int c = lane & 7;
#pragma unroll
    for (int j = 0; j < 4; ++j) { const int n = (lane >> 3) + 8 * j; const LAS float* s = scr + (8 * c) * 33 + n;
        u32x4 o; o.x = pk2(s[0 * 33], s[1 * 33]); o.y = pk2(s[2 * 33], s[3 * 33]); o.z = pk2(s[4 * 33], s[5 * 33]); o.w = pk2(s[6 * 33], s[7 * 33]);
        *(u32x4*)(WT + (size_t)(n0 + n) * ldw + koff + k0 + 8 * c) = o; }
    asm volatile("s_waitcnt lgkmcnt(0)" ::: "memory");
}
struct WSrc { const float *w_in, *wo_f, *wo_a, *wo_c, *wo_p, *w_out, *w_up, *w_down; };
constexpr int IT_A = 16 * 208;
constexpr int IT_B0 = 4 * 32, IT_B1 = 8 * 32, IT_B2 = 4 * 32, IT_B3 = 4 * 32, IT_B4 = 16 * 32, IT_B5 = 16 * 88, IT_B6 = 16 * 88, IT_B7 = 44 * 32;
constexpr int ITU_CAT = IT_A, ITU_DN = ITU_CAT + IT_B0 + IT_B1 + IT_B2 + IT_B3 + IT_B4, ITU_UPG = ITU_DN + IT_B7, ITU_UPV = ITU_UPG + IT_B5, ITU_END = ITU_UPV + IT_B6;
struct WDst { bf16_t *wa, *wcat, *wout, *wdn, *wupg, *wupv; };
template <int MASK  >
__device__ __forceinline__ void convert_items(const WSrc& S, const WDst& D, LAS float* scr, int lo, int hi, int wi, int nw, int lane) {
    for (int it = lo + wi; it < hi; it += nw) { int r = it;
        if (MASK & 1) { if (r < IT_A) { transpose_item<1>(S.w_in, NIN, 0, D.wa, 1024, 0, 208, scr, r, lane); continue; } } r -= IT_A;
        if (MASK & 2) {
            if (r < IT_B0) { transpose_item<0>(S.wo_f, 1024, 0, D.wcat, KCAT, 0, 32, scr, r, lane); continue; } r -= IT_B0;
            if (r < IT_B1) { transpose_item<0>(S.wo_a, 1024, 0, D.wcat, KCAT, 256, 32, scr, r, lane); continue; } r -= IT_B1;
            if (r < IT_B2) { transpose_item<0>(S.wo_c, 1024, 0, D.wcat, KCAT, 768, 32, scr, r, lane); continue; } r -= IT_B2;
            if (r < IT_B3) { transpose_item<0>(S.wo_p, 1024, 0, D.wcat, KCAT, 1024, 32, scr, r, lane); continue; } r -= IT_B3;
            if (r < IT_B4) { transpose_item<0>(S.w_out, 1024, 0, D.wout, 1024, 0, 32, scr, r, lane); continue; } r -= IT_B4;
        } else r -= IT_B0 + IT_B1 + IT_B2 + IT_B3 + IT_B4;
        if (MASK & 4) { if (r < IT_B7) { transpose_item<0>(S.w_down, 1024, 0, D.wdn, DFF, 0, 32, scr, r, lane); continue; } } r -= IT_B7;
        if (MASK & 8) { if (r < IT_B5) { transpose_item<0>(S.w_up, 2 * DFF, DFF, D.wupg, 1024, 0, 88, scr, r, lane); continue; } } r -= IT_B5;
        if (MASK & 16) { if (r < IT_B6) transpose_item<0>(S.w_up, 2 * DFF, 0, D.wupv, 1024, 0, 88, scr, r, lane); }
    }
}

__device__ __forceinline__ void mod_phase(const float* c, const float* c_ctx, const float* ada_w, const float* ada_b, float* MOD, LAS unsigned char* lds, int vcu, int G, int tid, int wave, int lane) {
    LAS float* sil = (LAS float*)lds;
    LAS float* red = (LAS float*)(lds + 12288);
    for (int i = tid; i < 3072; i += 512) { const float v = i < 2048 ? c[i] : c_ctx[i - 2048]; sil[i] = v * sigm(v); }
    __syncthreads();
    for (int item = vcu; item < 192; item += G) {
        const int l = item / 96, n = (item % 96) * 64 + lane;
        const float* W = ada_w + (size_t)l * 1024 * 6144 + n;
        float a0 = 0.f, a1 = 0.f, a2 = 0.f;
        for (int k = wave * 128; k < wave * 128 + 128; k += 64) { float w[64];
#pragma unroll
            for (int i = 0; i < 64; ++i) w[i] = W[(size_t)(k + i) * 6144];
#pragma unroll
            for (int i = 0; i < 64; ++i) { a0 += sil[k + i] * w[i]; a1 += sil[1024 + k + i] * w[i]; a2 += sil[2048 + k + i] * w[i]; } }
        red[(wave * 3 + 0) * 64 + lane] = a0; red[(wave * 3 + 1) * 64 + lane] = a1; red[(wave * 3 + 2) * 64 + lane] = a2;
        __syncthreads();
        if (wave < 3) { float s = ada_b[l * 6144 + n];
#pragma unroll
            for (int w = 0; w < 8; ++w) s += red[(w * 3 + wave) * 64 + lane];
            MOD[(size_t)(l * 3 + wave) * 6144 + n] = s; }
        __syncthreads();
    }
}
__device__ __forceinline__ void tables_phase(float* ROPE, f32x2* TW, int gt, int NGT) {
    for (int i = gt; i < 192 * 16; i += NGT) { const int pos = i >> 4, f = i & 15; const float inv = powf(10000.0f, -(float)f / 16.0f); const float ang = (float)(pos < 128 ? pos : pos - 128) * inv;
        float s, c; sincosf(ang, &s, &c); ROPE[pos * 32 + f] = c; ROPE[pos * 32 + 16 + f] = s; }
    for (int i = gt; i < 8192; i += NGT) { float s, c; sincospif((float)i * (1.0f / 4096.0f), &s, &c); TW[i] = (f32x2){c, -s}; }
}

template <bool LATBF>
__device__ __forceinline__ void norm_phase(const void* src_lat_, const float* src_ctx, int nrows, const float* gamma, const float* mod, int shoff, int scoff, bf16_t* HX, int gw, int NGW, int lane,
                                           const float* slab = nullptr, int nsl = 0, const float* cgate = nullptr, float* ctx_out = nullptr) {
    for (int m0 = gw; m0 < nrows; m0 += 4 * NGW) {
        f32x4 v[4][4]; float s[4];
#pragma unroll
        for (int u = 0; u < 4; ++u) { const int m = m0 + u * NGW; s[u] = 0.f;
            if (m < nrows) {
                if (LATBF && m < ML) { const u32x2* xb = (const u32x2*)((const bf16_t*)src_lat_ + (size_t)m * DM);
#pragma unroll
                    for (int j = 0; j < 4; ++j) { const u32x2 w = xb[lane + 64 * j]; v[u][j] = (f32x4){__uint_as_float(w.x << 16), __uint_as_float(w.x & 0xffff0000u), __uint_as_float(w.y << 16), __uint_as_float(w.y & 0xffff0000u)}; } }
                else { const float* xr = m < ML ? (const float*)src_lat_ + (size_t)m * DM : src_ctx + (size_t)(m - ML) * DM;
#pragma unroll
                    for (int j = 0; j < 4; ++j) v[u][j] = ((const f32x4*)xr)[lane + 64 * j]; }
                if (slab && m >= ML) {
#pragma unroll
                    for (int j = 0; j < 4; ++j) { f32x4 a = {0.f, 0.f, 0.f, 0.f};
                        for (int sl = 0; sl < nsl; ++sl) a += ((const f32x4*)(slab + (size_t)sl * 512 * 1024 + (size_t)(m - ML) * DM))[lane + 64 * j];
                        v[u][j] += ((const f32x4*)cgate)[lane + 64 * j] * a; ((f32x4*)(ctx_out + (size_t)(m - ML) * DM))[lane + 64 * j] = v[u][j]; } } } }
#pragma unroll
        for (int u = 0; u < 4; ++u) { const int m = m0 + u * NGW; if (m < nrows) {
#pragma unroll
            for (int j = 0; j < 4; ++j) s[u] += (v[u][j].x * v[u][j].x + v[u][j].y * v[u][j].y) + (v[u][j].z * v[u][j].z + v[u][j].w * v[u][j].w);
            const float rstd = 1.0f / sqrtf(wave_sum(s[u]) * (1.0f / DM) + EPS);
            const float* md = mod + (m < SEQ ? 0 : m < ML ? 1 : 2) * 6144;
#pragma unroll
            for (int j = 0; j < 4; ++j) { const int col = 4 * lane + 256 * j;
                const f32x4 g = *(const f32x4*)(gamma + col), sc = *(const f32x4*)(md + scoff + col), sh = *(const f32x4*)(md + shoff + col);
                const f32x4 o = v[u][j] * rstd * g * (sc + 1.0f) + sh;
                u32x2 w; w.x = pk2(o.x, o.y); w.y = pk2(o.z, o.w); *(u32x2*)(HX + (size_t)m * DM + col) = w; } } }
    }
}
__device__ __forceinline__ void final_norm_phase(const bf16_t* xb, float* out, const float* gamma, int gw, int NGW, int lane) {
    for (int m0 = gw; m0 < ML; m0 += 4 * NGW) {
        f32x4 v[4][4];
#pragma unroll
        for (int u = 0; u < 4; ++u) { const int m = m0 + u * NGW; if (m < ML) { const u32x2* xr = (const u32x2*)(xb + (size_t)m * DM);
#pragma unroll
            for (int j = 0; j < 4; ++j) { const u32x2 w = xr[lane + 64 * j]; v[u][j] = (f32x4){__uint_as_float(w.x << 16), __uint_as_float(w.x & 0xffff0000u), __uint_as_float(w.y << 16), __uint_as_float(w.y & 0xffff0000u)}; } } }
#pragma unroll
        for (int u = 0; u < 4; ++u) { const int m = m0 + u * NGW; if (m < ML) { float s = 0.f;
#pragma unroll
            for (int j = 0; j < 4; ++j) s += (v[u][j].x * v[u][j].x + v[u][j].y * v[u][j].y) + (v[u][j].z * v[u][j].z + v[u][j].w * v[u][j].w);
            const float rstd = 1.0f / sqrtf(wave_sum(s) * (1.0f / DM) + EPS);
#pragma unroll
            for (int j = 0; j < 4; ++j) { const f32x4 g = *(const f32x4*)(gamma + 4 * lane + 256 * j); ((f32x4*)(out + (size_t)m * DM))[lane + 64 * j] = v[u][j] * rstd * g; } } }
    }
}

#define SWZ(row, colB) ((row) * 256 + ((colB) ^ (((row) & 7) << 4)))
__device__ __forceinline__ int crow_(int r, int hi) { return (r & 3) + 8 * (r >> 2) + 4 * hi; }
__device__ __forceinline__ bf16x8 pack_bf8(const float* v) { u32x4 w; w.x = pk2(v[0], v[1]); w.y = pk2(v[2], v[3]); w.z = pk2(v[4], v[5]); w.w = pk2(v[6], v[7]); return __builtin_bit_cast(bf16x8, w); }
__device__ __forceinline__ void fft1_phase(const bf16_t* UF, const f32x2* TW, unsigned* FA, LAS unsigned char* lds, int vcu, int G, int tid, int wave, int lane) {
    const int tr = wave >> 1, tc = wave & 1, r32 = lane & 31, hi = lane >> 5;
    bf16x8 aRe[8], aIm[8];
#pragma unroll
    for (int ks = 0; ks < 8; ++ks) { float cv[8], sv[8];
#pragma unroll
        for (int j = 0; j < 8; ++j) { const int idx = ((32 * tr + r32) * (16 * ks + 8 * hi + j)) & 127; float s, c; sincospif((float)idx * (1.0f / 64.0f), &s, &c); cv[j] = c; sv[j] = -s; }
        aRe[ks] = pack_bf8(cv); aIm[ks] = pack_bf8(sv); }
    for (int item = vcu; item < 512; item += G) {
        const int b = item >> 8, g = (item >> 6) & 3, l2 = item & 63;
#pragma unroll
        for (int i = 0; i < 2; ++i) { const int q = tid + 512 * i, l1 = q >> 3, c8 = (q & 7) * 8;
            const u32x4 v = *(const u32x4*)(UF + (size_t)(b * SEQ + 64 * l1 + l2) * 256 + g * 64 + c8);
#pragma unroll
            for (int e = 0; e < 8; ++e) { const unsigned w = v[e >> 1]; *(LAS bf16_t*)(lds + SWZ(c8 + e, l1 * 2)) = (bf16_t)((e & 1) ? (w >> 16) : (w & 0xffffu)); } }
        __syncthreads();
        f32x16 re = {}, im = {};
#pragma unroll
        for (int ks = 0; ks < 8; ++ks) { const bf16x8 bx = *(const LAS bf16x8*)(lds + SWZ(32 * tc + r32, (16 * ks + 8 * hi) * 2));
            re = __builtin_amdgcn_mfma_f32_32x32x16_bf16(aRe[ks], bx, re, 0, 0, 0); im = __builtin_amdgcn_mfma_f32_32x32x16_bf16(aIm[ks], bx, im, 0, 0, 0); }
        unsigned* dst = FA + ((size_t)((b * 4 + g) * 64 + l2) * 128) * 64 + 32 * tc + r32;
#pragma unroll
        for (int r = 0; r < 16; ++r) { const int k1 = 32 * tr + crow_(r, hi); const f32x2 t = TW[k1 * l2];
            dst[(size_t)k1 * 64] = pk2(re[r] * t.x - im[r] * t.y, re[r] * t.y + im[r] * t.x); }
        __syncthreads();
    }
}
__device__ __forceinline__ void fft2_phase(const unsigned* FA, bf16_t* ACAT, LAS unsigned char* lds, int vcu, int G, int tid, int wave, int lane) {
    const int tr = wave >> 1, tc = wave & 1, r32 = lane & 31, hi = lane >> 5;
    bf16x8 a2[8], b3[8];
#pragma unroll
    for (int ks = 0; ks < 8; ++ks) { float av[8], bv[8];
#pragma unroll
        for (int j = 0; j < 8; ++j) { const int R = 32 * tr + r32, k = 16 * ks + 8 * hi + j, k2 = R & 63, ll = k & 63; float s, c; sincospif((float)((k2 * ll) & 63) * (1.0f / 32.0f), &s, &c);
            av[j] = (R < 64) ? ((k < 64) ? c : s) : ((k < 64) ? -s : c);
            const int m = 32 * tc + r32; float s2, c2; sincospif((float)((m * ll) & 63) * (1.0f / 32.0f), &s2, &c2); bv[j] = (k < 64) ? c2 : s2; }
        a2[ks] = pack_bf8(av); b3[ks] = pack_bf8(bv); }
    LAS unsigned char* Bt = lds;
    LAS unsigned char* Zt = lds + 16384;
    for (int item = vcu; item < 1024; item += G) {
        const int b = item >> 9, g = (item >> 7) & 3, k1 = item & 127;
#pragma unroll
        for (int i = 0; i < 2; ++i) { const int q = tid + 512 * i, l2 = q >> 4, c4 = (q & 15) * 4;
            const u32x4 v = *(const u32x4*)(FA + ((size_t)((b * 4 + g) * 64 + l2) * 128 + k1) * 64 + c4);
#pragma unroll
            for (int e = 0; e < 4; ++e) { *(LAS bf16_t*)(Bt + SWZ(c4 + e, l2 * 2)) = (bf16_t)(v[e] & 0xffffu); *(LAS bf16_t*)(Bt + SWZ(c4 + e, (64 + l2) * 2)) = (bf16_t)(v[e] >> 16); } }
        __syncthreads();
        f32x16 z = {};
#pragma unroll
        for (int ks = 0; ks < 8; ++ks) { const bf16x8 bx = *(const LAS bf16x8*)(Bt + SWZ(32 * tc + r32, (16 * ks + 8 * hi) * 2)); z = __builtin_amdgcn_mfma_f32_32x32x16_bf16(a2[ks], bx, z, 0, 0, 0); }
#pragma unroll
        for (int r = 0; r < 16; ++r) { const int R = 32 * tr + crow_(r, hi); *(LAS bf16_t*)(Zt + SWZ(R & 63, ((R >> 6) * 64 + 32 * tc + r32) * 2)) = (bf16_t)(pk2(z[r], 0.f) & 0xffffu); }
        __syncthreads();
        if (wave < 4) { f32x16 y = {};
#pragma unroll
            for (int ks = 0; ks < 8; ++ks) { const bf16x8 ax = *(const LAS bf16x8*)(Zt + SWZ(32 * tr + r32, (16 * ks + 8 * hi) * 2)); y = __builtin_amdgcn_mfma_f32_32x32x16_bf16(ax, b3[ks], y, 0, 0, 0); }
#pragma unroll
            for (int r = 0; r < 16; ++r) { const int k2 = 32 * tr + crow_(r, hi); ACAT[(size_t)(b * SEQ + k1 + 128 * k2) * KCAT + g * 64 + 32 * tc + r32] = (bf16_t)(pk2(y[r] * 0.001381067932f, 0.f) & 0xffffu); } }
        __syncthreads();
    }
}
__device__ __forceinline__ void ctxdft_item(int item, const bf16_t* UF, bf16_t* ACAT, LAS unsigned char* lds, int tid, int wave, int lane) {
    const int b = item >> 4, g = (item >> 2) & 3, kc = item & 3;
    const int tr = wave >> 1, tc = wave & 1, r32 = lane & 31, hi = lane >> 5;
    LAS unsigned char* Xt = lds;
    LAS unsigned char* Zt = lds + 32768;
#pragma unroll
    for (int i = 0; i < 4; ++i) { const int q = tid + 512 * i, l = q >> 3, c8 = (q & 7) * 8;
        const u32x4 v = *(const u32x4*)(UF + (size_t)(ML + b * CTXL + l) * 256 + g * 64 + c8);
#pragma unroll
        for (int e = 0; e < 8; ++e) { const unsigned w = v[e >> 1]; const int row = c8 + e; *(LAS bf16_t*)(Xt + row * 512 + ((((l >> 3) ^ (row & 7)) << 4) | ((l & 7) * 2))) = (bf16_t)((e & 1) ? (w >> 16) : (w & 0xffffu)); } }
    __syncthreads();
    f32x16 z = {};
    const int R = 32 * tr + r32, kk = 64 * kc + (R & 63);
#pragma unroll 4
    for (int ks = 0; ks < 16; ++ks) { float av[8];
#pragma unroll
        for (int j = 0; j < 8; ++j) { const int l = 16 * ks + 8 * hi + j; float s, c; sincospif((float)((kk * l) & 255) * (1.0f / 128.0f), &s, &c); av[j] = (R < 64) ? c : -s; }
        const int row = 32 * tc + r32, ch = (16 * ks + 8 * hi) >> 3;
        const bf16x8 bx = *(const LAS bf16x8*)(Xt + row * 512 + ((ch ^ (row & 7)) << 4));
        z = __builtin_amdgcn_mfma_f32_32x32x16_bf16(pack_bf8(av), bx, z, 0, 0, 0); }
#pragma unroll
    for (int r = 0; r < 16; ++r) { const int Rr = 32 * tr + crow_(r, hi); *(LAS bf16_t*)(Zt + SWZ(Rr & 63, ((Rr >> 6) * 64 + 32 * tc + r32) * 2)) = (bf16_t)(pk2(z[r], 0.f) & 0xffffu); }
    __syncthreads();
    if (wave < 4) { f32x16 y = {};
#pragma unroll
        for (int ks = 0; ks < 8; ++ks) { float bv[8];
#pragma unroll
            for (int j = 0; j < 8; ++j) { const int k = 16 * ks + 8 * hi + j, m = 32 * tc + r32; float s2, c2; sincospif((float)((m * (k & 63)) & 63) * (1.0f / 32.0f), &s2, &c2); bv[j] = (k < 64) ? c2 : s2; }
            const bf16x8 ax = *(const LAS bf16x8*)(Zt + SWZ(32 * tr + r32, (16 * ks + 8 * hi) * 2)); y = __builtin_amdgcn_mfma_f32_32x32x16_bf16(ax, pack_bf8(bv), y, 0, 0, 0); }
#pragma unroll
        for (int r = 0; r < 16; ++r) { const int k = 64 * kc + 32 * tr + crow_(r, hi); ACAT[(size_t)(ML + b * CTXL + k) * KCAT + g * 64 + 32 * tc + r32] = (bf16_t)(pk2(y[r] * (1.0f / 128.0f), 0.f) & 0xffffu); } }
    __syncthreads();
}

__device__ __forceinline__ void conv_item(int item, const bf16_t* ZG, const float* cw  , const float* cb, const float* lng, const float* lnb, bf16_t* ACAT, LAS unsigned char* lds, int tid, int wave, int lane) {
    const int row0 = item * 64; const bool lat = row0 < ML; const int s0 = lat ? (row0 & ~(SEQ - 1)) : (ML + ((row0 - ML) & ~(CTXL - 1))), s1 = s0 + (lat ? SEQ : CTXL);
    LAS float* zt = (LAS float*)lds;
#pragma unroll
    for (int i = 0; i < 6; ++i) { const int q = tid + 512 * i; if (q < 94 * 32) { const int rr = q >> 5, c8 = (q & 31) * 8, gr = row0 - 15 + rr;
        u32x4 v = {0u, 0u, 0u, 0u}; if (gr >= s0 && gr < s1) v = *(const u32x4*)(ZG + (size_t)gr * 256 + c8);
        *(LAS f32x4*)(zt + rr * 256 + c8) = (f32x4){bf2f(v.x & 0xffffu), __uint_as_float(v.x & 0xffff0000u), bf2f(v.y & 0xffffu), __uint_as_float(v.y & 0xffff0000u)};
        *(LAS f32x4*)(zt + rr * 256 + c8 + 4) = (f32x4){bf2f(v.z & 0xffffu), __uint_as_float(v.z & 0xffff0000u), bf2f(v.w & 0xffffu), __uint_as_float(v.w & 0xffff0000u)}; } }
    const int c = tid & 255, half = tid >> 8;
    float w[31];
#pragma unroll
    for (int t = 0; t < 31; ++t) w[t] = cw[t * 256 + c];
    float acc[32]; const float bias = cb[c];
    __syncthreads();
#pragma unroll
    for (int r0 = 0; r0 < 32; r0 += 4) { float v[34];
#pragma unroll
        for (int i = 0; i < 34; ++i) v[i] = zt[(half * 32 + r0 + i) * 256 + c];
        float a0 = bias, a1 = bias, a2 = bias, a3 = bias;
#pragma unroll
        for (int t = 0; t < 31; ++t) { a0 += w[t] * v[t]; a1 += w[t] * v[t + 1]; a2 += w[t] * v[t + 2]; a3 += w[t] * v[t + 3]; }
        acc[r0] = a0; acc[r0 + 1] = a1; acc[r0 + 2] = a2; acc[r0 + 3] = a3; }
    __syncthreads();
#pragma unroll
    for (int r = 0; r < 32; ++r) zt[(half * 32 + r) * 256 + c] = acc[r];
    __syncthreads();
    const f32x4 gg = *(const f32x4*)(lng + 4 * lane), bb = *(const f32x4*)(lnb + 4 * lane);
#pragma unroll
    for (int i = 0; i < 8; ++i) { const int r = wave * 8 + i; const f32x4 v = *(const LAS f32x4*)(zt + r * 256 + 4 * lane);
        const float mu = wave_sum((v.x + v.y) + (v.z + v.w)) * (1.0f / 256.0f); const f32x4 d = v - mu;
        const float var = wave_sum((d.x * d.x + d.y * d.y) + (d.z * d.z + d.w * d.w)) * (1.0f / 256.0f); const float rs = 1.0f / sqrtf(var + EPS);
        f32x4 o = d * rs * gg + bb; o.x *= sigm(o.x); o.y *= sigm(o.y); o.z *= sigm(o.z); o.w *= sigm(o.w);
        u32x2 pw; pw.x = pk2(o.x, o.y); pw.y = pk2(o.z, o.w); *(u32x2*)(ACAT + (size_t)(row0 + r) * KCAT + 768 + 4 * lane) = pw; }
    __syncthreads();
}
__device__ __forceinline__ void pool_phase(const bf16_t* UP, const float* pw  , const float* psc, bf16_t* ACAT, int nitems, int first, LAS unsigned char* lds, int G, int tid, int wave, int lane) {
    const int g = wave >> 1, tc = wave & 1, r32 = lane & 31, hi = lane >> 5;
    bf16x8 bw[4];
#pragma unroll
    for (int ks = 0; ks < 4; ++ks) { float v[8];
#pragma unroll
        for (int j = 0; j < 8; ++j) v[j] = pw[g * 4096 + (16 * ks + 8 * hi + j) * 64 + 32 * tc + r32];
        bw[ks] = pack_bf8(v); }
    const float osc = psc[g * 64 + 32 * tc + r32];
    LAS float* ut = (LAS float*)lds;
    LAS unsigned char* dt = lds + 81920;
    for (int item = first; item < nitems; item += G) {
        const int row0 = item * 64; const bool lat = row0 < ML; const int s0 = lat ? (row0 & ~(SEQ - 1)) : (ML + ((row0 - ML) & ~(CTXL - 1))), L = lat ? SEQ : CTXL, s1 = s0 + L;
#pragma unroll
        for (int i = 0; i < 5; ++i) { const int q = tid + 512 * i, rr = q >> 5, c8 = (q & 31) * 8, gr = row0 - 8 + rr;
            u32x4 v = {0u, 0u, 0u, 0u}; if (gr >= s0 && gr < s1) v = *(const u32x4*)(UP + (size_t)gr * 256 + c8);
            *(LAS f32x4*)(ut + rr * 256 + c8) = (f32x4){bf2f(v.x & 0xffffu), __uint_as_float(v.x & 0xffff0000u), bf2f(v.y & 0xffffu), __uint_as_float(v.y & 0xffff0000u)};
            *(LAS f32x4*)(ut + rr * 256 + c8 + 4) = (f32x4){bf2f(v.z & 0xffffu), __uint_as_float(v.z & 0xffff0000u), bf2f(v.w & 0xffffu), __uint_as_float(v.w & 0xffff0000u)}; }
        __syncthreads();
#pragma unroll
        for (int i = 0; i < 4; ++i) { const int q = tid + 512 * i, lr = q >> 5, c8 = (q & 31) * 8, gg = c8 >> 6, hw = 1 << gg, tt = row0 + lr - s0;
            f32x4 sa = {0.f, 0.f, 0.f, 0.f}, sb = {0.f, 0.f, 0.f, 0.f};
            for (int o = -hw; o < hw; ++o) { sa += *(const LAS f32x4*)(ut + (lr + 8 + o) * 256 + c8); sb += *(const LAS f32x4*)(ut + (lr + 8 + o) * 256 + c8 + 4); }
            const int lo = tt - hw < 0 ? 0 : tt - hw, hh = tt + hw - 1 > L - 1 ? L - 1 : tt + hw - 1; const float inv = 1.0f / (float)(hh - lo + 1);
            const f32x4 ua = *(const LAS f32x4*)(ut + (lr + 8) * 256 + c8), ub = *(const LAS f32x4*)(ut + (lr + 8) * 256 + c8 + 4);
            const f32x4 da = sa * inv - ua, db = sb * inv - ub;
            u32x4 w; w.x = pk2(da.x, da.y); w.y = pk2(da.z, da.w); w.z = pk2(db.x, db.y); w.w = pk2(db.z, db.w);
            *(LAS u32x4*)(dt + lr * 512 + ((((c8 >> 3) ^ (lr & 7)) << 4))) = w; }
        __syncthreads();
#pragma unroll
        for (int rt = 0; rt < 2; ++rt) { f32x16 y = {};
#pragma unroll
            for (int ks = 0; ks < 4; ++ks) { const int row = 32 * rt + r32, ch = (g * 64 + 16 * ks + 8 * hi) >> 3;
                const bf16x8 ax = *(const LAS bf16x8*)(dt + row * 512 + ((ch ^ (row & 7)) << 4)); y = __builtin_amdgcn_mfma_f32_32x32x16_bf16(ax, bw[ks], y, 0, 0, 0); }
#pragma unroll
            for (int r = 0; r < 16; ++r) ACAT[(size_t)(row0 + 32 * rt + crow_(r, hi)) * KCAT + 1024 + g * 64 + 32 * tc + r32] = (bf16_t)(pk2(y[r] * osc, 0.f) & 0xffffu); }
        __syncthreads();
    }
}

__device__ __forceinline__ void ctx_gate_combine(const float* slab, const unsigned char* Gc  , bf16_t* Yc, int gw, int NGW, int lane) {
    for (int r = gw; r < MC; r += NGW) {
#pragma unroll
        for (int j = 0; j < 4; ++j) { const int col = 4 * lane + 256 * j; f32x4 y = {0.f, 0.f, 0.f, 0.f};
#pragma unroll
            for (int sl = 0; sl < 5; ++sl) { const int b = sl == 0 ? 0 : sl <= 2 ? 1 : sl - 1;
                const f32x4 p = *(const f32x4*)(slab + (size_t)sl * 512 * 1024 + (size_t)r * 1024 + col); const unsigned q = *(const unsigned*)(Gc + (size_t)r * 4096 + b * 1024 + col);
                y[0] += p[0] * (float)(q & 255u); y[1] += p[1] * (float)((q >> 8) & 255u); y[2] += p[2] * (float)((q >> 16) & 255u); y[3] += p[3] * (float)(q >> 24); }
            y = y * (1.0f / 255.0f);
            u32x2 w; w.x = pk2(y[0], y[1]); w.y = pk2(y[2], y[3]); *(u32x2*)(Yc + (size_t)r * 1024 + col) = w; }
    }
}
constexpr int NPHASE = 22;
struct Args { const float* in[30]; float* out; unsigned char* ws; int ph_lo, ph_hi, li, pad; };
__global__ void __launch_bounds__(512, 2) __attribute__((amdgpu_waves_per_eu(2, 2))) fwd_kernel(Args args) {
    extern __shared__ __attribute__((aligned(16))) unsigned char lds[];
    LAS unsigned char* L = (LAS unsigned char*)lds;
    volatile LAS unsigned* MISC = (volatile LAS unsigned*)(L + MISC_OFF);
    const int tid0 = threadIdx.x; const int wave0 = __builtin_amdgcn_readfirstlane(tid0 >> 6);
    const int G = gridDim.x, bx0 = blockIdx.x, vcu0 = (G % 8 == 0) ? (bx0 % 8) * (G / 8) + bx0 / 8 : bx0;
    const int NGW = G * 8;
    gu32* ctl = (gu32*)(args.ws + WS_CTL);
    for (int u = tid0; u < (LDS_BYTES - LDSCTL_OFF) / 4; u += 512) ((LAS unsigned*)(L + LDSCTL_OFF))[u] = 0u;
    __syncthreads();
    volatile LAS unsigned long long* PT = (volatile LAS unsigned long long*)(L + PT_OFF);
    if (tid0 < 32) PT[tid0] = ((const __attribute__((address_space(4))) unsigned long long*)__builtin_amdgcn_kernarg_segment_ptr())[tid0];
    __syncthreads();
#define FRESH() int tid, vcu = vcu0, bx = bx0; asm volatile("v_mbcnt_lo_u32_b32 %0, -1, 0\n\tv_mbcnt_hi_u32_b32 %0, -1, %0" : "=v"(tid)); tid += wave0 * 64; asm volatile("" : "+v"(tid), "+s"(vcu), "+s"(bx)); const int lane = tid & 63, wave = __builtin_amdgcn_readfirstlane(tid >> 6), gw = vcu * 8 + wave; (void)lane; (void)gw; (void)bx; \
    LAS float* scr = (LAS float*)(L + wave * 16384); (void)scr;
#define PTR(i) ((const float*)(const GAS float*)ldptr(PT, (i)))
#define OUTP ((float*)(GAS float*)ldptr(PT, 30))
#define WSP ((unsigned char*)(GAS unsigned char*)ldptr(PT, 31))
    XcdBarrier bar; bar.bar = (unsigned*)(ctl + CW_BAR) + args.li * XCD_BAR_WORDS; bar.x = 0; bar.st = nullptr;
    if (MK_N_LAUNCHES != NPHASE) bar = xcd_barrier_post((unsigned*)(ctl + CW_BAR) + args.li * XCD_BAR_WORDS, MISC + 8);
#ifndef BARX2
#define BARX2 0
#endif
#define GRID_BAR() do { if (MK_N_LAUNCHES == NPHASE) { if (tid0 == 0) __hip_atomic_store(ctl + CW_TMO, 0xBADBA0u, RLX_AGENT); } else { xcd_barrier(bar); if (BARX2) xcd_barrier(bar); } } while (0)
    const int lo = args.ph_lo, hi = args.ph_hi;
#ifndef PHASE_MASK
#define PHASE_MASK 0xFFF
#endif
#ifndef ATTM
#define ATTM 3
#endif
#ifndef X1REP
#define X1REP 0
#endif
#ifndef X1M
#define X1M 31
#endif
#define PH_EN(kind) ((PHASE_MASK >> (kind)) & 1)
#ifndef REP_MASK
#define REP_MASK 0
#endif
#define NREP(kind) (((REP_MASK >> (kind)) & 1) ? 2 : 1)
#define IN(k) (lo <= (k) && (k) < hi)
#define BOTH(k) (IN(k) && IN((k) + 1))
#define WSRC(S, l) WSrc S; S.w_in = PTR(8) + (size_t)(l) * 1024 * NIN; S.wo_f = PTR(20) + (size_t)(l) * 256 * 1024; S.wo_a = PTR(21) + (size_t)(l) * 512 * 1024; \
    S.wo_c = PTR(22) + (size_t)(l) * 256 * 1024; S.wo_p = PTR(23) + (size_t)(l) * 256 * 1024; S.w_out = PTR(24) + (size_t)(l) * 1024 * 1024; \
    S.w_up = PTR(25) + (size_t)(l) * 1024 * 2 * DFF; S.w_down = PTR(28) + (size_t)(l) * DFF * 1024;
#define ws WSP
#define OUTHI ((unsigned char*)OUTP + 32 * MiB)
#define WA1 ((bf16_t*)OUTHI)
#define WUPG1 ((bf16_t*)(OUTHI + 13 * MiB))
#define WUPV1 ((bf16_t*)(OUTHI + 13 * MiB + (size_t)2816 * 1024 * 2))
#define WDST0 {(bf16_t*)(ws + WS_WA), (bf16_t*)(ws + WS_WCAT), (bf16_t*)(ws + WS_WOUT), (bf16_t*)(ws + WS_WDN), (bf16_t*)(ws + WS_WUPG), (bf16_t*)(ws + WS_WUPV)}
#define WDST1 {WA1, (bf16_t*)(ws + WS_WCAT), (bf16_t*)(ws + WS_WOUT), (bf16_t*)(ws + WS_WDN), WUPG1, WUPV1}
#define TAIL_CONVERT(MASK, nwg_, lo_, hi_) do { const int rem_ = (nwg_) % G; if (rem_ == 0 || bx >= rem_) { __syncthreads(); WSRC(S1, 1); const WDst D1 = WDST1; \
        convert_items<MASK>(S1, D1, scr, (lo_), (hi_), (rem_ ? bx - rem_ : bx) * 8 + wave, (rem_ ? G - rem_ : G) * 8, lane); } } while (0)
#define MOD ((float*)(WSP + WS_MOD))
#define ROPE ((float*)(WSP + WS_ROPE))
#define TW ((f32x2*)(WSP + WS_TW))
#define XC ((float*)(WSP + WS_XC))
#define HX ((bf16_t*)(WSP + WS_HX))
#define FA ((f32x2*)(WSP + WS_FA))
#define Qb ((bf16_t*)(WSP + WS_Q))
#define Kb ((bf16_t*)(WSP + WS_K))
#define Vb ((bf16_t*)(WSP + WS_V))
#define Yb ((bf16_t*)(WSP + WS_Y))
#define Gb (WSP + WS_G)
#define ACAT ((bf16_t*)(WSP + WS_ACAT))
#define UF ((bf16_t*)(WSP + WS_UF))
#define ZG ((bf16_t*)(WSP + WS_ZG))
#define UP ((bf16_t*)(WSP + WS_UP))
#define GT ((bf16_t*)(WSP + WS_GT))
#define Hb ((bf16_t*)(WSP + WS_H))

    for (int rep = 0; rep < NREP(0); ++rep) if (PH_EN(0) && IN(0)) { FRESH();
        mod_phase(PTR(1), PTR(3), PTR(6), PTR(7), MOD, L, vcu, G, tid, wave, lane);
        tables_phase(ROPE, TW, vcu * 512 + tid, G * 512);
        for (int i = vcu * 512 + tid; i < MC * DM / 4; i += G * 512) ((f32x4*)XC)[i] = ((const f32x4*)PTR(2))[i];
        WSRC(S0, 0); { const WDst D0 = WDST0; convert_items<31>(S0, D0, scr, 0, ITU_END, gw, NGW, lane); }
        if (BOTH(0)) GRID_BAR();
    }
#pragma nounroll
    for (int l = 0; l < 2; ++l) {
        const int pb = 1 + 10 * l;
#define mod (MOD + l * 3 * 6144)
#define XBF ((bf16_t*)OUTP)
#define xc ((l == 0) ? PTR(2) : (const float*)XC)
        const int Mact = (l == 0) ? MT : ML;
        for (int rep = 0; rep < NREP(1); ++rep) if (PH_EN(1) && IN(pb)) { FRESH(); if (l == 0) norm_phase<false>(PTR(0), xc, MT, PTR(4) + l * DM, mod, 0, 1024, HX, gw, NGW, lane);
            else norm_phase<true>(XBF, xc, MT, PTR(4) + l * DM, mod, 0, 1024, HX, gw, NGW, lane, (const float*)Gb, 11, MOD + 2 * 6144 + 5120, XC);
            if (BOTH(pb)) GRID_BAR(); }
        for (int rep = 0; rep < NREP(2); ++rep) if (PH_EN(2) && IN(pb + 1)) { FRESH();
            pg8::Gemm g{HX, l == 0 ? (const bf16_t*)(ws + WS_WA) : (const bf16_t*)WA1, MT, NIN, 1024}; pg8::StaticOrder S; S.init(MT, NIN, G, bx);
            pg8::EpiIn E{UF, ZG, UP, Qb, Kb, Vb, Gb, ROPE};
            pg8::gemm_phase<pg8::EpiIn, pg8::StaticOrder, true, true>(L, g, S, E, tid);
            TAIL_CONVERT(7, (MT / 256) * (NIN / 256), l == 0 ? 0 : ITU_CAT, l == 0 ? IT_A : ITU_UPG);
            if (BOTH(pb + 1)) GRID_BAR();
        }
        for (int rep = 0; rep < NREP(3); ++rep) if (PH_EN(3) && IN(pb + 2)) { FRESH();
            for (int r1 = 0; r1 < ((X1REP & 1) ? 2 : 1); ++r1) if (X1M & 1) fft1_phase(UF, TW, (unsigned*)FA, L, vcu, G, tid, wave, lane);
            for (int r1 = 0; r1 < ((X1REP & 2) ? 2 : 1); ++r1) if (X1M & 2) for (int it = vcu; it < Mact / 64; it += G) conv_item(it, ZG, PTR(14) + l * 31 * 256, PTR(15) + l * 256, PTR(16) + l * 256, PTR(17) + l * 256, ACAT, L, tid, wave, lane);
            for (int r1 = 0; r1 < ((X1REP & 4) ? 2 : 1); ++r1) if (X1M & 4) pool_phase(UP, PTR(18) + l * 4 * 4096, PTR(19) + l * 256, ACAT, Mact / 64, (vcu + 248) % G, L, G, tid, wave, lane);
            if ((X1M & 8) && l == 0) for (int it = (vcu + 224) % G; it < 32; it += G) ctxdft_item(it, UF, ACAT, L, tid, wave, lane);
            if (l == 0) {
                const float lam_init = 0.2f;
                const float d1 = wave_sum(PTR(9)[lane] * PTR(10)[lane]), d2 = wave_sum(PTR(11)[lane] * PTR(12)[lane]);
                const float lam = __builtin_bit_cast(float, __builtin_amdgcn_readfirstlane(__builtin_bit_cast(int, expf(d1) - expf(d2) + lam_init)));
                for (int v = (vcu + 200) % G; v < 16; v += G) { const int b = v >> 3, h = (v >> 1) & 3, row0 = ML + b * CTXL + (v & 1) * 128;
                    att2::attn_unit<0>(Qb + (size_t)row0 * 512 + h * 128, Kb + (size_t)b * KVL * 512 + h * 128, Vb + (size_t)b * KVL * 512 + h * 128, CTXL,
                                       ACAT + (size_t)row0 * KCAT + 256 + h * 128, lam, 1.0f - lam_init, PTR(13), (char*)lds, tid); }
            }
            if (BOTH(pb + 2)) GRID_BAR();
        }
        for (int rep = 0; rep < NREP(4); ++rep) if (PH_EN(4) && IN(pb + 3)) { FRESH();
            if (ATTM & 1) fft2_phase((const unsigned*)FA, ACAT, L, vcu, G, tid, wave, lane);
            const float lam_init = (l == 0) ? 0.2f : 0.35550906759096926f;
            const float d1 = wave_sum(PTR(9)[l * 64 + lane] * PTR(10)[l * 64 + lane]), d2 = wave_sum(PTR(11)[l * 64 + lane] * PTR(12)[l * 64 + lane]);
            const float lam = __builtin_bit_cast(float, __builtin_amdgcn_readfirstlane(__builtin_bit_cast(int, expf(d1) - expf(d2) + lam_init)));
            const int nun = 512;
            if (ATTM & 2) for (int u = vcu; u < nun; u += G) {
                int b, h, row0, nkeys;
                if (u < 512) { const int x = (u & 255) >> 5, qb = (u & 31) + 32 * (u >> 8); b = x >> 2; h = x & 3; row0 = b * SEQ + qb * 128; nkeys = KVL; }
                else { const int v = u - 512; b = v >> 3; h = (v >> 1) & 3; row0 = ML + b * CTXL + (v & 1) * 128; nkeys = CTXL; }
#if ATT_V == 2
                att2::attn_unit<0>(Qb + (size_t)row0 * 512 + h * 128,
#else
                att::attn_unit<0>(Qb + (size_t)row0 * 512 + h * 128,
#endif
                               Kb + (size_t)b * KVL * 512 + h * 128, Vb + (size_t)b * KVL * 512 + h * 128, nkeys,
                               ACAT + (size_t)row0 * KCAT + 256 + h * 128, lam, 1.0f - lam_init, PTR(13) + l * 128, (char*)lds, tid);
            }
            if (l == 0) {
                pg8::Gemm gc{ACAT + (size_t)ML * KCAT, (const bf16_t*)(ws + WS_WCAT), MC, 1024, 256, KCAT}; pg8::BranchSliceOrder Sc{G, bx};
                pg8::EpiSlab Ec{(float*)UF};
                pg8::gemm_phase<pg8::EpiSlab, pg8::BranchSliceOrder, true, true>(L, gc, Sc, Ec, tid);
            }
#if defined(ATT_PROBE)
            int tid2 = tid, vcu2 = vcu; asm volatile("" : "+v"(tid2), "+s"(vcu2));
            for (int u = vcu2; u < 512; u += G) {
                const int x = (u & 255) >> 5, qb = (u & 31) + 32 * (u >> 8), b = x >> 2, h = x & 3, row0 = b * SEQ + qb * 128;
                att2::attn_unit<ATT_PROBE>(Qb + (size_t)row0 * 512 + h * 128, Kb + (size_t)b * KVL * 512 + h * 128, Vb + (size_t)b * KVL * 512 + h * 128, KVL,
                               Hb + (size_t)row0 * KCAT + 256 + h * 128, lam, 1.0f - lam_init, PTR(13) + l * 128, (char*)lds, tid2);
            }
#endif
            if (BOTH(pb + 3)) GRID_BAR();
        }
        for (int rep = 0; rep < NREP(5); ++rep) if (PH_EN(5) && IN(pb + 4)) { FRESH();
            if (l == 0) ctx_gate_combine((const float*)UF, Gb + (size_t)ML * 4096, Yb + (size_t)ML * 1024, gw, NGW, lane);
            pg8::Gemm g{ACAT, (const bf16_t*)(ws + WS_WCAT), ML, 1024, KCAT}; pg8::StaticOrder S; S.init(ML, 1024, G, bx);
            pg8::EpiBranch E{Gb, Yb};
            pg8::gemm_phase<pg8::EpiBranch, pg8::StaticOrder, true, true>(L, g, S, E, tid);
            if (BOTH(pb + 4)) GRID_BAR();
        }
        for (int rep = 0; rep < (l == 0 ? NREP(6) : 1); ++rep) if (PH_EN(6) && IN(pb + 5)) { FRESH();
            pg8::Gemm g{Yb, (const bf16_t*)(ws + WS_WOUT), ML, 1024, 1024}; pg8::StaticOrder S; S.init(ML, 1024, G, bx);
            pg8::EpiRes E{l == 0 ? PTR(0) : (const float*)nullptr, XBF, xc, XBF, XC, mod, 2048};
            pg8::gemm_phase<pg8::EpiRes, pg8::StaticOrder, true, true>(L, g, S, E, tid);
            if (l == 0) {
                pg8::Gemm gc{Yb + (size_t)ML * 1024, (const bf16_t*)(ws + WS_WOUT), MC, 1024, 256, 1024}; pg8::SplitKOrder Sc{4, 256, G, bx};
                pg8::EpiSlab Ec{(float*)Gb};
                pg8::gemm_phase<pg8::EpiSlab, pg8::SplitKOrder, true, true>(L, gc, Sc, Ec, tid);
            }
            if (BOTH(pb + 5)) GRID_BAR();
        }
        for (int rep = 0; rep < NREP(7); ++rep) if (PH_EN(7) && IN(pb + 6)) { FRESH(); if (l == 0) norm_phase<true>(XBF, XC, Mact, PTR(5) + l * DM, mod, 3072, 4096, HX, gw, NGW, lane, (const float*)Gb, 4, mod + 2 * 6144 + 2048, XC);
            else norm_phase<true>(XBF, XC, Mact, PTR(5) + l * DM, mod, 3072, 4096, HX, gw, NGW, lane);
            if (BOTH(pb + 6)) GRID_BAR(); }
        for (int rep = 0; rep < NREP(8); ++rep) if (PH_EN(8) && IN(pb + 7)) { FRESH();
            pg8::Gemm g{HX, l == 0 ? (const bf16_t*)(ws + WS_WUPG) : (const bf16_t*)WUPG1, Mact, DFF, 1024}; pg8::StaticOrder S; S.init(Mact, DFF, G, bx);
            pg8::EpiBf E{GT, DFF};
            pg8::gemm_phase<pg8::EpiBf, pg8::StaticOrder, true, true>(L, g, S, E, tid);
            if (l == 0) TAIL_CONVERT(8, (MT / 256) * (DFF / 256), ITU_UPG, ITU_UPV);
            if (BOTH(pb + 7)) GRID_BAR();
        }
        for (int rep = 0; rep < NREP(9); ++rep) if (PH_EN(9) && IN(pb + 8)) { FRESH();
            pg8::Gemm g{HX, l == 0 ? (const bf16_t*)(ws + WS_WUPV) : (const bf16_t*)WUPV1, Mact, DFF, 1024}; pg8::StaticOrder S; S.init(Mact, DFF, G, bx);
            pg8::EpiVal E{GT, Hb, PTR(26) + l * 3 * DFF, PTR(27) + l * DFF};
            pg8::gemm_phase<pg8::EpiVal, pg8::StaticOrder, true, true>(L, g, S, E, tid);
            if (l == 0) TAIL_CONVERT(16, (MT / 256) * (DFF / 256), ITU_UPV, ITU_END);
            if (BOTH(pb + 8)) GRID_BAR();
        }
        if (PH_EN(10) && IN(pb + 9)) { FRESH();
            pg8::Gemm g{Hb, (const bf16_t*)(ws + WS_WDN), ML, 1024, DFF}; pg8::StaticOrder S; S.init(ML, 1024, G, bx);
            pg8::EpiRes E{(const float*)nullptr, XBF, XC, l == 0 ? XBF : HX, XC, mod, 5120};
            pg8::gemm_phase<pg8::EpiRes, pg8::StaticOrder, true, true>(L, g, S, E, tid);
            if (l == 0) {
                pg8::Gemm gc{Hb + (size_t)ML * DFF, (const bf16_t*)(ws + WS_WDN), MC, 1024, 256, DFF}; pg8::SplitKOrder Sc{11, 256, G, bx};
                pg8::EpiSlab Ec{(float*)Gb};
                pg8::gemm_phase<pg8::EpiSlab, pg8::SplitKOrder, true, true>(L, gc, Sc, Ec, tid);
            }
            if (BOTH(pb + 9)) GRID_BAR();
        }
    }
    if (PH_EN(11) && IN(21)) { FRESH(); final_norm_phase(HX, OUTP, PTR(29), gw, NGW, lane); }
#undef IN
#undef BOTH
#undef mod
#undef XBF
#undef xc
#undef ws
#undef OUTHI
#undef WA1
#undef WUPG1
#undef WUPV1
#undef WDST0
#undef WDST1
#undef TAIL_CONVERT
#undef MOD
#undef ROPE
#undef TW
#undef XC
#undef HX
#undef FA
#undef Qb
#undef Kb
#undef Vb
#undef Yb
#undef Gb
#undef ACAT
#undef UF
#undef ZG
#undef UP
#undef GT
#undef Hb
#undef PTR
#undef OUTP
#undef WSP
}

extern "C" void kernel_launch(void* const* d_in, const int* in_sizes, int n_in, void* d_out, int out_size, void* d_ws, size_t ws_size, hipStream_t stream) {
    static int grid = 0;
    if (grid == 0) {
        if (n_in != 30 || in_sizes[0] != ML * DM || out_size != ML * DM || ws_size < WS_END) {
            fprintf(stderr, "kernel_launch: unexpected shapes: n_in %d in0 %d out %d ws %zu (need >= %zu)\n", n_in, n_in > 0 ? in_sizes[0] : -1, out_size, ws_size, (size_t)WS_END); grid = -1; return; }
        int dev = 0, cus = 0, per_cu = 0;
        if (hipGetDevice(&dev) != hipSuccess || hipDeviceGetAttribute(&cus, hipDeviceAttributeMultiprocessorCount, dev) != hipSuccess) { grid = -1; return; }
        if (hipFuncSetAttribute((const void*)fwd_kernel, hipFuncAttributeMaxDynamicSharedMemorySize, LDS_BYTES) != hipSuccess) { fprintf(stderr, "kernel_launch: hipFuncSetAttribute failed\n"); grid = -1; return; }
        if (hipOccupancyMaxActiveBlocksPerMultiprocessor(&per_cu, (const void*)fwd_kernel, 512, LDS_BYTES) != hipSuccess || per_cu < 1) {
            fprintf(stderr, "kernel_launch: occupancy query reports %d blocks per CU\n", per_cu); (void)hipGetLastError(); grid = -1; return; }
        grid = cus;
    }
    if (grid < 0) return;
    (void)hipMemsetAsync((char*)d_ws + WS_CTL, 0, CTL_ZERO_BYTES, stream);
    Args a{};
    for (int i = 0; i < 30; ++i) a.in[i] = (const float*)d_in[i];
    a.out = (float*)d_out; a.ws = (unsigned char*)d_ws;
    for (int li = 0; li < MK_N_LAUNCHES; ++li) {
        if (MK_N_LAUNCHES == NPHASE) { a.ph_lo = li; a.ph_hi = li + 1; a.li = 0; }
        else { a.ph_lo = (int)((long)NPHASE * li / MK_N_LAUNCHES); a.ph_hi = (int)((long)NPHASE * (li + 1) / MK_N_LAUNCHES); a.li = li; }
        hipLaunchKernelGGL(fwd_kernel, dim3(grid), dim3(512), LDS_BYTES, stream, a);
    }
}
```

Measured before the change: 2.585 ms.

## Reschedule attention softmax/PV interleave and precompute FFT twiddle tables in workspace

Moves part of the PV matmul and half of the exp2 work from the H2 stage into the H1 QK stage of the attention inner loop, aiming to balance MFMA and VALU work across the two half-iterations. Precomputes the bf16 DFT fragment tables once in the first phase into a new workspace region, replacing per-phase sincospif recomputation in fft1/fft2. It also recomputes lane indices in EpiSlab via mbcnt and adds a TAILREP knob that defaults to 1. The attention reordering raises register pressure and could disturb the existing LDS/DMA overlap. The table loads add global reads in place of ALU work.

```diff
diff --git a/kernel.hip b/kernel.hip
--- a/kernel.hip
+++ b/kernel.hip
@@ -33,6 +33,7 @@
 constexpr size_t WS_MOD = 1 * MiB;
 constexpr size_t WS_ROPE = WS_MOD + 2 * 3 * 6144 * 4;
 constexpr size_t WS_TW = WS_ROPE + 192 * 32 * 4;
+constexpr size_t WS_FT = WS_MOD + 512 * 1024;
 constexpr size_t WS_XC = 2 * MiB;
 constexpr size_t WS_WA = 4 * MiB;
 constexpr size_t WS_WCAT = 17 * MiB;
@@ -54,7 +55,7 @@
 constexpr size_t WS_GT = 71 * MiB;
 constexpr size_t WS_H = 162 * MiB;
 constexpr size_t WS_END = 256 * MiB;
-static_assert(WS_TW + 8192 * 8 <= WS_XC && WS_WDN + (size_t)1024 * 2816 * 2 <= WS_HX && WS_V + (size_t)MT * 512 * 2 <= WS_G && WS_G + (size_t)MT * 4096 <= WS_ACAT, "ws map 1");
+static_assert(WS_TW + 8192 * 8 <= WS_FT && WS_FT + 4 * 4096 * 16 <= WS_XC && WS_WDN + (size_t)1024 * 2816 * 2 <= WS_HX && WS_V + (size_t)MT * 512 * 2 <= WS_G && WS_G + (size_t)MT * 4096 <= WS_ACAT, "ws map 1");
 static_assert(WS_ACAT + (size_t)MT * 1280 * 2 <= WS_UF && WS_UP + (size_t)MT * 256 * 2 <= WS_END && WS_GT + (size_t)MT * 2816 * 2 <= WS_H && WS_H + (size_t)MT * 2816 * 2 <= WS_END, "ws map 2");
 static_assert(WS_HX + (size_t)MT * 1024 * 2 <= WS_Q && (size_t)2 * 4 * 128 * 64 * 64 * 8 <= (size_t)MT * 1024 * 2, "ws map 3");
 constexpr int CW_TMO = 0, CW_CODE = 1, CW_BAR = 4096;
@@ -317,7 +318,9 @@
 struct EpiSlab {
     static constexpr bool PERM = false, AFTER_DRAIN = false, RESCALE = false;
     float* slab;
-    __device__ __forceinline__ void operator()(const f32x4 (&acc)[2][2][4][2], const Unit& u, int wr, int wc, int fr, int fq) const {
+    __device__ __forceinline__ void operator()(const f32x4 (&acc)[2][2][4][2], const Unit& u, int wr, int wc, int, int) const {
+        int ln; asm volatile("v_mbcnt_lo_u32_b32 %0, -1, 0\n\tv_mbcnt_hi_u32_b32 %0, -1, %0" : "=v"(ln));
+        const int fr = ln & 15, fq = ln >> 4;
         float* o = slab + (size_t)u.sl * 512 * 1024 + (size_t)(u.pm * 256 + wr * 64 + fr) * 1024 + u.pn * 256 + wc * 32 + 4 * fq;
 #pragma unroll
         for (int ai = 0; ai < 2; ++ai)
@@ -710,32 +713,36 @@
 #define PKB(P, B, A0, A1, PW) do { if constexpr (!(VAR & 1)) { const unsigned b0_ = cvt2bf(P[B + 4], P[B + 5]), b1_ = cvt2bf(P[B + 6], P[B + 7]); \
     auto r0_ = __builtin_amdgcn_permlane32_swap(A0, b0_, false, false); auto r1_ = __builtin_amdgcn_permlane32_swap(A1, b1_, false, false); \
     PW = (u32x4){r0_[0], r1_[0], r0_[1], r1_[1]}; sacc += P[B + 4]; sacc += P[B + 5]; sacc += P[B + 6]; sacc += P[B + 7]; } } while (0)
-#define H1(C0, C1, P0, P1, KOFF, FIN) do { \
-    float sacc = 0.f; unsigned a0_ = 0, a1_ = 0; \
+#define VRD(VOFF, ks, d0, LO, HI) do { LO = vtr(vp0 + (VOFF) + v_rd_off(d0, ks, 0)); HI = vtr(vp0 + (VOFF) + v_rd_off(d0, ks, 1)); } while (0)
+#define PAF(k) __builtin_bit_cast(bf16x8, pw##k)
+#define EX(X, i) do { if constexpr (!(VAR & 2)) X[i] = __builtin_amdgcn_exp2f(X[i]); } while (0)
+#define PIN2(X, Y) asm volatile("" : "+v"(X), "+v"(Y))
+#define H1(C0, C1, P0, P1, KOFF, VOFF, FIN) do { \
+    float sacc = 0.f; unsigned a0_ = 0, a1_ = 0; s16x4 l0, h0, l1, h1; \
     bf16x8 f0 = KF(KOFF, 0, 0), f1 = KF(KOFF, 0, 1), f2 = KF(KOFF, 1, 0); SBAR(); \
-    MF(C0, f0, qr[0], negm); { f0 = KF(KOFF, 1, 1); if (FIN) PKA(P0, 0, a0_, a1_); } SBAR(); \
-    MF(C1, f1, qr[0], negm); { f1 = KF(KOFF, 2, 0); if (FIN) PKB(P0, 0, a0_, a1_, pw0); } SBAR(); \
-    MF(C0, f2, qr[1], C0);   { f2 = KF(KOFF, 2, 1); if (FIN) PKA(P0, 8, a0_, a1_); } SBAR(); \
-    MF(C1, f0, qr[1], C1);   { f0 = KF(KOFF, 3, 0); if (FIN) PKB(P0, 8, a0_, a1_, pw1); } SBAR(); \
-    MF(C0, f1, qr[2], C0);   { f1 = KF(KOFF, 3, 1); if (FIN) PKA(P1, 0, a0_, a1_); } SBAR(); \
-    MF(C1, f2, qr[2], C1);   { if (FIN) PKB(P1, 0, a0_, a1_, pw2); } SBAR(); \
-    MF(C0, f0, qr[3], C0);   { if (FIN) PKA(P1, 8, a0_, a1_); } SBAR(); \
-    MF(C1, f1, qr[3], C1);   { if (FIN) PKB(P1, 8, a0_, a1_, pw3); } SBAR(); \
+    MF(C0, f0, qr[0], negm); { f0 = KF(KOFF, 1, 1); if (FIN) { EX(P1, 8); PKA(P0, 0, a0_, a1_); PIN2(P0, P1); } } SBAR(); \
+    MF(C1, f1, qr[0], negm); { f1 = KF(KOFF, 2, 0); if (FIN) { EX(P1, 9); PKB(P0, 0, a0_, a1_, pw0); PIN2(P0, P1); } } SBAR(); \
+    MF(C0, f2, qr[1], C0);   { f2 = KF(KOFF, 2, 1); if (FIN) { VRD(VOFF, 0, 0, l0, h0); EX(P1, 10); PKA(P0, 8, a0_, a1_); PIN2(P0, P1); } } SBAR(); \
+    MF(C1, f0, qr[1], C1);   { f0 = KF(KOFF, 3, 0); if (FIN) { VRD(VOFF, 0, 1, l1, h1); EX(P1, 11); PKB(P0, 8, a0_, a1_, pw1); PIN2(P0, P1); } } SBAR(); \
+    if (FIN) { MF(o[0], PAF(0), VF(l0, h0), o[0]); VRD(VOFF, 0, 2, l0, h0); EX(P1, 12); PKA(P1, 0, a0_, a1_); PIN2(P0, P1); } SBAR(); \
+    MF(C0, f1, qr[2], C0);   { f1 = KF(KOFF, 3, 1); if (FIN) { EX(P1, 13); PKB(P1, 0, a0_, a1_, pw2); PIN2(P0, P1); } } SBAR(); \
+    if (FIN) { MF(o[1], PAF(0), VF(l1, h1), o[1]); VRD(VOFF, 0, 3, l1, h1); EX(P1, 14); PIN2(P0, P1); } SBAR(); \
+    MF(C1, f2, qr[2], C1);   { if (FIN) { EX(P1, 15); PKA(P1, 8, a0_, a1_); PIN2(P0, P1); } } SBAR(); \
+    if (FIN) { MF(o[2], PAF(0), VF(l0, h0), o[2]); } SBAR(); \
+    MF(C0, f0, qr[3], C0);   { if (FIN) PKB(P1, 8, a0_, a1_, pw3); } SBAR(); \
+    if (FIN) { MF(o[3], PAF(0), VF(l1, h1), o[3]); } SBAR(); \
+    MF(C1, f1, qr[3], C1); SBAR(); \
     if (FIN) { auto rr_ = __builtin_amdgcn_permlane32_swap(__float_as_uint(sacc), __float_as_uint(sacc), false, false); l_reg += __uint_as_float(rr_[0]) + __uint_as_float(rr_[1]); } \
   } while (0)
-#define VRD(VOFF, ks, d0, LO, HI) do { LO = vtr(vp0 + (VOFF) + v_rd_off(d0, ks, 0)); HI = vtr(vp0 + (VOFF) + v_rd_off(d0, ks, 1)); } while (0)
-#define PAF(k) __builtin_bit_cast(bf16x8, pw##k)
 #define MX3(a, b, c) ((VAR & 2) ? (a) : fmaxf(fmaxf((a), (b)), (c)))
-#define EX(X, i) do { if constexpr (!(VAR & 2)) X[i] = __builtin_amdgcn_exp2f(X[i]); } while (0)
-#define PIN2(X, Y) asm volatile("" : "+v"(X), "+v"(Y))
 #define H2(C0, C1, VOFF, DOPV, FIRST) do { \
     s16x4 l0, h0, l1, h1, l2, h2; float ma, mb, rm; \
-    if (DOPV) { VRD(VOFF, 0, 0, l0, h0); VRD(VOFF, 0, 1, l1, h1); VRD(VOFF, 0, 2, l2, h2); } SBAR(); \
-    if (DOPV) { MF(o[0], PAF(0), VF(l0, h0), o[0]); VRD(VOFF, 0, 3, l0, h0); } ma = MX3(C0[0], C0[1], C1[0]); mb = MX3(C0[2], C0[3], C1[1]); ma = MX3(ma, C1[2], C1[3]); mb = MX3(mb, C0[4], C0[5]); SBAR(); \
-    if (DOPV) { MF(o[1], PAF(0), VF(l1, h1), o[1]); VRD(VOFF, 1, 0, l1, h1); } ma = MX3(ma, C0[6], C0[7]); mb = MX3(mb, C1[4], C1[5]); ma = MX3(ma, C1[6], C1[7]); mb = MX3(mb, C0[8], C0[9]); SBAR(); \
-    if (DOPV) { MF(o[2], PAF(0), VF(l2, h2), o[2]); VRD(VOFF, 1, 1, l2, h2); } ma = MX3(ma, C0[10], C0[11]); mb = MX3(mb, C1[8], C1[9]); ma = MX3(ma, C1[10], C1[11]); mb = MX3(mb, C0[12], C0[13]); SBAR(); \
-    if (DOPV) { MF(o[3], PAF(0), VF(l0, h0), o[3]); VRD(VOFF, 1, 2, l0, h0); } ma = MX3(ma, C0[14], C0[15]); mb = MX3(mb, C1[12], C1[13]); ma = MX3(ma, C1[14], C1[15]); rm = fmaxf(ma, mb); SBAR(); \
-    if (DOPV) { MF(o[0], PAF(1), VF(l1, h1), o[0]); VRD(VOFF, 1, 3, l1, h1); } \
+    if (DOPV) { VRD(VOFF, 1, 0, l0, h0); VRD(VOFF, 1, 1, l1, h1); VRD(VOFF, 1, 2, l2, h2); } SBAR(); \
+    if (DOPV) { MF(o[0], PAF(1), VF(l0, h0), o[0]); VRD(VOFF, 1, 3, l0, h0); } ma = MX3(C0[0], C0[1], C1[0]); mb = MX3(C0[2], C0[3], C1[1]); ma = MX3(ma, C1[2], C1[3]); mb = MX3(mb, C0[4], C0[5]); SBAR(); \
+    if (DOPV) { MF(o[1], PAF(1), VF(l1, h1), o[1]); VRD(VOFF, 2, 0, l1, h1); } ma = MX3(ma, C0[6], C0[7]); mb = MX3(mb, C1[4], C1[5]); ma = MX3(ma, C1[6], C1[7]); mb = MX3(mb, C0[8], C0[9]); SBAR(); \
+    if (DOPV) { MF(o[2], PAF(1), VF(l2, h2), o[2]); VRD(VOFF, 2, 1, l2, h2); } ma = MX3(ma, C0[10], C0[11]); mb = MX3(mb, C1[8], C1[9]); ma = MX3(ma, C1[10], C1[11]); mb = MX3(mb, C0[12], C0[13]); SBAR(); \
+    if (DOPV) { MF(o[3], PAF(1), VF(l0, h0), o[3]); VRD(VOFF, 2, 2, l0, h0); } ma = MX3(ma, C0[14], C0[15]); mb = MX3(mb, C1[12], C1[13]); ma = MX3(ma, C1[14], C1[15]); rm = fmaxf(ma, mb); SBAR(); \
+    if (DOPV) { MF(o[0], PAF(2), VF(l1, h1), o[0]); VRD(VOFF, 2, 3, l1, h1); } \
     { auto rr_ = __builtin_amdgcn_permlane32_swap(__float_as_uint(rm), __float_as_uint(rm), false, false); rm = fmaxf(__uint_as_float(rr_[0]), __uint_as_float(rr_[1])); } SBAR(); \
     resc = false; \
     if (FIRST || __builtin_expect(__any(rm > THRL), 0)) { const float dl = FIRST ? rm : fmaxf(rm, 0.f); mhat += dl; \
@@ -743,17 +750,13 @@
       _Pragma("unroll") for (int r = 0; r < 16; ++r) negm[r] = -mhat; \
       if (!(FIRST)) { const float f = __builtin_amdgcn_exp2f(-dl); l_reg *= f; if (hi == 0) al_l[r32] = f; resc = true; } } \
     SBAR(); \
-    if (DOPV) { MF(o[1], PAF(1), VF(l2, h2), o[1]); VRD(VOFF, 2, 0, l2, h2); } EX(C0, 0); EX(C0, 1); EX(C0, 2); PIN2(C0, C1); SBAR(); \
-    if (DOPV) { MF(o[2], PAF(1), VF(l0, h0), o[2]); VRD(VOFF, 2, 1, l0, h0); } EX(C0, 3); EX(C0, 4); EX(C0, 5); PIN2(C0, C1); SBAR(); \
-    if (DOPV) { MF(o[3], PAF(1), VF(l1, h1), o[3]); VRD(VOFF, 2, 2, l1, h1); } EX(C0, 6); EX(C0, 7); EX(C0, 8); PIN2(C0, C1); SBAR(); \
-    if (DOPV) { MF(o[0], PAF(2), VF(l2, h2), o[0]); VRD(VOFF, 2, 3, l2, h2); } EX(C0, 9); EX(C0, 10); EX(C0, 11); PIN2(C0, C1); SBAR(); \
-    if (DOPV) { MF(o[1], PAF(2), VF(l0, h0), o[1]); VRD(VOFF, 3, 0, l0, h0); } EX(C0, 12); EX(C0, 13); EX(C0, 14); PIN2(C0, C1); SBAR(); \
-    if (DOPV) { MF(o[2], PAF(2), VF(l1, h1), o[2]); VRD(VOFF, 3, 1, l1, h1); } EX(C0, 15); EX(C1, 0); EX(C1, 1); PIN2(C0, C1); SBAR(); \
-    if (DOPV) { MF(o[3], PAF(2), VF(l2, h2), o[3]); VRD(VOFF, 3, 2, l2, h2); } EX(C1, 2); EX(C1, 3); EX(C1, 4); PIN2(C0, C1); SBAR(); \
-    if (DOPV) { MF(o[0], PAF(3), VF(l0, h0), o[0]); VRD(VOFF, 3, 3, l0, h0); } EX(C1, 5); EX(C1, 6); EX(C1, 7); PIN2(C0, C1); SBAR(); \
-    if (DOPV) { MF(o[1], PAF(3), VF(l1, h1), o[1]); } EX(C1, 8); EX(C1, 9); EX(C1, 10); PIN2(C0, C1); SBAR(); \
-    if (DOPV) { MF(o[2], PAF(3), VF(l2, h2), o[2]); } EX(C1, 11); EX(C1, 12); EX(C1, 13); PIN2(C0, C1); SBAR(); \
-    if (DOPV) { MF(o[3], PAF(3), VF(l0, h0), o[3]); } EX(C1, 14); EX(C1, 15); PIN2(C0, C1); SBAR(); \
+    if (DOPV) { MF(o[1], PAF(2), VF(l2, h2), o[1]); VRD(VOFF, 3, 0, l2, h2); } EX(C0, 0); EX(C0, 1); EX(C0, 2); EX(C0, 3); PIN2(C0, C1); SBAR(); \
+    if (DOPV) { MF(o[2], PAF(2), VF(l0, h0), o[2]); VRD(VOFF, 3, 1, l0, h0); } EX(C0, 4); EX(C0, 5); EX(C0, 6); EX(C0, 7); PIN2(C0, C1); SBAR(); \
+    if (DOPV) { MF(o[3], PAF(2), VF(l1, h1), o[3]); VRD(VOFF, 3, 2, l1, h1); } EX(C0, 8); EX(C0, 9); EX(C0, 10); EX(C0, 11); PIN2(C0, C1); SBAR(); \
+    if (DOPV) { MF(o[0], PAF(3), VF(l2, h2), o[0]); VRD(VOFF, 3, 3, l2, h2); } EX(C0, 12); EX(C0, 13); EX(C0, 14); EX(C0, 15); PIN2(C0, C1); SBAR(); \
+    if (DOPV) { MF(o[1], PAF(3), VF(l0, h0), o[1]); } EX(C1, 0); EX(C1, 1); EX(C1, 2); EX(C1, 3); PIN2(C0, C1); SBAR(); \
+    if (DOPV) { MF(o[2], PAF(3), VF(l1, h1), o[2]); } EX(C1, 4); EX(C1, 5); EX(C1, 6); EX(C1, 7); PIN2(C0, C1); SBAR(); \
+    if (DOPV) { MF(o[3], PAF(3), VF(l2, h2), o[3]); } SBAR(); \
     if (resc) { asm volatile("s_waitcnt lgkmcnt(0)" ::: "memory"); \
       _Pragma("unroll") for (int d = 0; d < 4; ++d) _Pragma("unroll") for (int r = 0; r < 16; ++r) o[d][r] *= al_l[crow(r, hi)]; } \
   } while (0)
@@ -763,19 +766,19 @@
   DMAK(0, 0); DMAK(1, 1); DMAV(0, 0);
   BARW(0);
   if (ATT_STAGGER && comp == 1) __builtin_amdgcn_s_barrier();
-  H1(pA0, pA1, pB0, pB1, 0, false);
+  H1(pA0, pA1, pB0, pB1, 0, 0, false);
   BARW(0);
   DMAK(2, 2); DMAV(1, SHM_V); SBAR();
   H2(pA0, pA1, 0, false, true);
   BARW(4);
   int va = 0, vb = SHM_V, vc = 2 * SHM_V;
   for (int j = 1; j + 1 < NT; j += 2) {
-    PRIO1(1); H1(pB0, pB1, pA0, pA1, vb, true); PRIO1(0);
+    PRIO1(1); H1(pB0, pB1, pA0, pA1, vb, va, true); PRIO1(0);
     BARW(0);
     DMAK(j + 2, va >> 14); DMAV(j + 1, vc); SBAR();
     PRIO(1); H2(pB0, pB1, va, true, false); PRIO(0);
     BARW(4);
-    PRIO1(1); H1(pA0, pA1, pB0, pB1, vc, true); PRIO1(0);
+    PRIO1(1); H1(pA0, pA1, pB0, pB1, vc, vb, true); PRIO1(0);
     BARW(0);
     if (j + 3 < NT) DMAK(j + 3, vb >> 14);
     DMAV(j + 2, va); SBAR();
@@ -783,11 +786,12 @@
     BARW(4);
     { const int t = va; va = vc; vc = vb; vb = t; }
   }
-  H1(pB0, pB1, pA0, pA1, vb, true);
+  H1(pB0, pB1, pA0, pA1, vb, va, true);
   BARW(0);
   H2(pB0, pB1, va, true, false);
   BARW(0);
   { float sacc = 0.f; unsigned a0_ = 0, a1_ = 0;
+    EX(pB1, 8); EX(pB1, 9); EX(pB1, 10); EX(pB1, 11); EX(pB1, 12); EX(pB1, 13); EX(pB1, 14); EX(pB1, 15);
     PKA(pB0, 0, a0_, a1_); PKB(pB0, 0, a0_, a1_, pw0); PKA(pB0, 8, a0_, a1_); PKB(pB0, 8, a0_, a1_, pw1); PKA(pB1, 0, a0_, a1_); PKB(pB1, 0, a0_, a1_, pw2); PKA(pB1, 8, a0_, a1_); PKB(pB1, 8, a0_, a1_, pw3);
     auto rr_ = __builtin_amdgcn_permlane32_swap(__float_as_uint(sacc), __float_as_uint(sacc), false, false); l_reg += __uint_as_float(rr_[0]) + __uint_as_float(rr_[1]); }
   SBAR(); PVONLY(vb);
@@ -1056,14 +1060,22 @@
 #define SWZ(row, colB) ((row) * 256 + ((colB) ^ (((row) & 7) << 4)))
 __device__ __forceinline__ int crow_(int r, int hi) { return (r & 3) + 8 * (r >> 2) + 4 * hi; }
 __device__ __forceinline__ bf16x8 pack_bf8(const float* v) { u32x4 w; w.x = pk2(v[0], v[1]); w.y = pk2(v[2], v[3]); w.z = pk2(v[4], v[5]); w.w = pk2(v[6], v[7]); return __builtin_bit_cast(bf16x8, w); }
-__device__ __forceinline__ void fft1_phase(const bf16_t* UF, const f32x2* TW, unsigned* FA, LAS unsigned char* lds, int vcu, int G, int tid, int wave, int lane) {
+__device__ __forceinline__ void fft_tables_phase(u32x4* FT, int gt, int NGT) {
+    for (int i = gt; i < 4096; i += NGT) { const int ks = i >> 9, t = i & 511, wave = t >> 6, lane = t & 63, tr = wave >> 1, tc = wave & 1, r32 = lane & 31, hi = lane >> 5;
+        float cv[8], sv[8], av[8], bv[8];
+#pragma unroll
+        for (int j = 0; j < 8; ++j) { const int idx = ((32 * tr + r32) * (16 * ks + 8 * hi + j)) & 127; float s, c; sincospif((float)idx * (1.0f / 64.0f), &s, &c); cv[j] = c; sv[j] = -s; }
+#pragma unroll
+        for (int j = 0; j < 8; ++j) { const int R = 32 * tr + r32, k = 16 * ks + 8 * hi + j, k2 = R & 63, ll = k & 63; float s, c; sincospif((float)((k2 * ll) & 63) * (1.0f / 32.0f), &s, &c);
+            av[j] = (R < 64) ? ((k < 64) ? c : s) : ((k < 64) ? -s : c);
+            const int m = 32 * tc + r32; float s2, c2; sincospif((float)((m * ll) & 63) * (1.0f / 32.0f), &s2, &c2); bv[j] = (k < 64) ? c2 : s2; }
+        FT[i] = __builtin_bit_cast(u32x4, pack_bf8(cv)); FT[4096 + i] = __builtin_bit_cast(u32x4, pack_bf8(sv)); FT[8192 + i] = __builtin_bit_cast(u32x4, pack_bf8(av)); FT[12288 + i] = __builtin_bit_cast(u32x4, pack_bf8(bv)); }
+}
+__device__ __forceinline__ void fft1_phase(const bf16_t* UF, const f32x2* TW, const u32x4* FT, unsigned* FA, LAS unsigned char* lds, int vcu, int G, int tid, int wave, int lane) {
     const int tr = wave >> 1, tc = wave & 1, r32 = lane & 31, hi = lane >> 5;
     bf16x8 aRe[8], aIm[8];
 #pragma unroll
-    for (int ks = 0; ks < 8; ++ks) { float cv[8], sv[8];
-#pragma unroll
-        for (int j = 0; j < 8; ++j) { const int idx = ((32 * tr + r32) * (16 * ks + 8 * hi + j)) & 127; float s, c; sincospif((float)idx * (1.0f / 64.0f), &s, &c); cv[j] = c; sv[j] = -s; }
-        aRe[ks] = pack_bf8(cv); aIm[ks] = pack_bf8(sv); }
+    for (int ks = 0; ks < 8; ++ks) { aRe[ks] = __builtin_bit_cast(bf16x8, FT[ks * 512 + tid]); aIm[ks] = __builtin_bit_cast(bf16x8, FT[4096 + ks * 512 + tid]); }
     for (int item = vcu; item < 512; item += G) {
         const int b = item >> 8, g = (item >> 6) & 3, l2 = item & 63;
 #pragma unroll
@@ -1083,16 +1095,11 @@
         __syncthreads();
     }
 }
-__device__ __forceinline__ void fft2_phase(const unsigned* FA, bf16_t* ACAT, LAS unsigned char* lds, int vcu, int G, int tid, int wave, int lane) {
+__device__ __forceinline__ void fft2_phase(const unsigned* FA, const u32x4* FT, bf16_t* ACAT, LAS unsigned char* lds, int vcu, int G, int tid, int wave, int lane) {
     const int tr = wave >> 1, tc = wave & 1, r32 = lane & 31, hi = lane >> 5;
     bf16x8 a2[8], b3[8];
 #pragma unroll
-    for (int ks = 0; ks < 8; ++ks) { float av[8], bv[8];
-#pragma unroll
-        for (int j = 0; j < 8; ++j) { const int R = 32 * tr + r32, k = 16 * ks + 8 * hi + j, k2 = R & 63, ll = k & 63; float s, c; sincospif((float)((k2 * ll) & 63) * (1.0f / 32.0f), &s, &c);
-            av[j] = (R < 64) ? ((k < 64) ? c : s) : ((k < 64) ? -s : c);
-            const int m = 32 * tc + r32; float s2, c2; sincospif((float)((m * ll) & 63) * (1.0f / 32.0f), &s2, &c2); bv[j] = (k < 64) ? c2 : s2; }
-        a2[ks] = pack_bf8(av); b3[ks] = pack_bf8(bv); }
+    for (int ks = 0; ks < 8; ++ks) { a2[ks] = __builtin_bit_cast(bf16x8, FT[8192 + ks * 512 + tid]); b3[ks] = __builtin_bit_cast(bf16x8, FT[12288 + ks * 512 + tid]); }
     LAS unsigned char* Bt = lds;
     LAS unsigned char* Zt = lds + 16384;
     for (int item = vcu; item < 1024; item += G) {
@@ -1260,6 +1267,9 @@
 #define WSP ((unsigned char*)(GAS unsigned char*)ldptr(PT, 31))
     XcdBarrier bar; bar.bar = (unsigned*)(ctl + CW_BAR) + args.li * XCD_BAR_WORDS; bar.x = 0; bar.st = nullptr;
     if (MK_N_LAUNCHES != NPHASE) bar = xcd_barrier_post((unsigned*)(ctl + CW_BAR) + args.li * XCD_BAR_WORDS, MISC + 8);
+#ifndef TAILREP
+#define TAILREP 1
+#endif
 #ifndef BARX2
 #define BARX2 0
 #endif
@@ -1295,10 +1305,11 @@
 #define WDST0 {(bf16_t*)(ws + WS_WA), (bf16_t*)(ws + WS_WCAT), (bf16_t*)(ws + WS_WOUT), (bf16_t*)(ws + WS_WDN), (bf16_t*)(ws + WS_WUPG), (bf16_t*)(ws + WS_WUPV)}
 #define WDST1 {WA1, (bf16_t*)(ws + WS_WCAT), (bf16_t*)(ws + WS_WOUT), (bf16_t*)(ws + WS_WDN), WUPG1, WUPV1}
 #define TAIL_CONVERT(MASK, nwg_, lo_, hi_) do { const int rem_ = (nwg_) % G; if (rem_ == 0 || bx >= rem_) { __syncthreads(); WSRC(S1, 1); const WDst D1 = WDST1; \
-        convert_items<MASK>(S1, D1, scr, (lo_), (hi_), (rem_ ? bx - rem_ : bx) * 8 + wave, (rem_ ? G - rem_ : G) * 8, lane); } } while (0)
+        for (int tr_ = 0; tr_ < TAILREP; ++tr_) convert_items<MASK>(S1, D1, scr, (lo_), (hi_), (rem_ ? bx - rem_ : bx) * 8 + wave, (rem_ ? G - rem_ : G) * 8, lane); } } while (0)
 #define MOD ((float*)(WSP + WS_MOD))
 #define ROPE ((float*)(WSP + WS_ROPE))
 #define TW ((f32x2*)(WSP + WS_TW))
+#define FT ((u32x4*)(WSP + WS_FT))
 #define XC ((float*)(WSP + WS_XC))
 #define HX ((bf16_t*)(WSP + WS_HX))
 #define FA ((f32x2*)(WSP + WS_FA))
@@ -1316,7 +1327,7 @@
 
     for (int rep = 0; rep < NREP(0); ++rep) if (PH_EN(0) && IN(0)) { FRESH();
         mod_phase(PTR(1), PTR(3), PTR(6), PTR(7), MOD, L, vcu, G, tid, wave, lane);
-        tables_phase(ROPE, TW, vcu * 512 + tid, G * 512);
+        tables_phase(ROPE, TW, vcu * 512 + tid, G * 512); fft_tables_phase(FT, ((vcu + 128) % G) * 512 + tid, G * 512);
         for (int i = vcu * 512 + tid; i < MC * DM / 4; i += G * 512) ((f32x4*)XC)[i] = ((const f32x4*)PTR(2))[i];
         WSRC(S0, 0); { const WDst D0 = WDST0; convert_items<31>(S0, D0, scr, 0, ITU_END, gw, NGW, lane); }
         if (BOTH(0)) GRID_BAR();
@@ -1339,7 +1350,7 @@
             if (BOTH(pb + 1)) GRID_BAR();
         }
         for (int rep = 0; rep < NREP(3); ++rep) if (PH_EN(3) && IN(pb + 2)) { FRESH();
-            for (int r1 = 0; r1 < ((X1REP & 1) ? 2 : 1); ++r1) if (X1M & 1) fft1_phase(UF, TW, (unsigned*)FA, L, vcu, G, tid, wave, lane);
+            for (int r1 = 0; r1 < ((X1REP & 1) ? 2 : 1); ++r1) if (X1M & 1) fft1_phase(UF, TW, FT, (unsigned*)FA, L, vcu, G, tid, wave, lane);
             for (int r1 = 0; r1 < ((X1REP & 2) ? 2 : 1); ++r1) if (X1M & 2) for (int it = vcu; it < Mact / 64; it += G) conv_item(it, ZG, PTR(14) + l * 31 * 256, PTR(15) + l * 256, PTR(16) + l * 256, PTR(17) + l * 256, ACAT, L, tid, wave, lane);
             for (int r1 = 0; r1 < ((X1REP & 4) ? 2 : 1); ++r1) if (X1M & 4) pool_phase(UP, PTR(18) + l * 4 * 4096, PTR(19) + l * 256, ACAT, Mact / 64, (vcu + 248) % G, L, G, tid, wave, lane);
             if ((X1M & 8) && l == 0) for (int it = (vcu + 224) % G; it < 32; it += G) ctxdft_item(it, UF, ACAT, L, tid, wave, lane);
@@ -1354,7 +1365,7 @@
             if (BOTH(pb + 2)) GRID_BAR();
         }
         for (int rep = 0; rep < NREP(4); ++rep) if (PH_EN(4) && IN(pb + 3)) { FRESH();
-            if (ATTM & 1) fft2_phase((const unsigned*)FA, ACAT, L, vcu, G, tid, wave, lane);
+            if (ATTM & 1) fft2_phase((const unsigned*)FA, FT, ACAT, L, vcu, G, tid, wave, lane);
             const float lam_init = (l == 0) ? 0.2f : 0.35550906759096926f;
             const float d1 = wave_sum(PTR(9)[l * 64 + lane] * PTR(10)[l * 64 + lane]), d2 = wave_sum(PTR(11)[l * 64 + lane] * PTR(12)[l * 64 + lane]);
             const float lam = __builtin_bit_cast(float, __builtin_amdgcn_readfirstlane(__builtin_bit_cast(int, expf(d1) - expf(d2) + lam_init)));
@@ -1450,6 +1461,7 @@
 #undef MOD
 #undef ROPE
 #undef TW
+#undef FT
 #undef XC
 #undef HX
 #undef FA
```

Result: no change. 2.549 ms (-1.4%).
